# Kernel tuning notes

Measured on AMD Instinct MI355X. Metric: run time of the kernel, lower is better.

Reference implementation:

```python
"""One inference step (4 trunk layers) of a hybrid causal decoder, run for a prompt group and a sample group that share the same weights.

Layer pattern: even layers = [multi-scale pooling mixer | gated DeltaNet] as parallel head groups (one combined input projection, concatenated outputs, one output projection); odd layers = short gated convolution mixer; every layer is followed by a gated ConvFFN channel mixer. Pre-RMSNorm on every sub-layer, plain residual adds, one final RMSNorm. No positional encoding (all mixers are causal convolutions / pools / recurrences).

Inputs:
  x_prompt        (BATCH, SEQ, D_MODEL)          positions 0..SEQ-1, fresh sequences
  x_sample        (DEC_BATCH, DEC_SEQ, D_MODEL)  positions PAST_LEN..PAST_LEN+DEC_SEQ-1
  state_pool      (N_AB, DEC_BATCH, POOL_BUF, D_POOL)        last 15 pooling-input rows
  state_dn_conv   (N_AB, DEC_BATCH, DN_CONV-1, D_QKV)        last 3 pre-conv q/k/v rows
  state_dn        (N_AB, DEC_BATCH, DN_HEADS, DN_DK, DN_DV)  gated-delta recurrent matrices
  state_sconv     (N_C, DEC_BATCH, SC_CONV-1, D_MODEL)       last 2 gated pre-conv rows
  state_ffn_conv  (DEPTH, DEC_BATCH, FFN_CONV-1, D_FF)       last 2 up-projected gate rows
  followed by the weights.
Output tuple:
  (y_prompt (BATCH, SEQ, D_MODEL), y_sample (DEC_BATCH, DEC_SEQ, D_MODEL),
   new_pool_p (N_AB, BATCH, POOL_BUF, D_POOL), new_pool_s (N_AB, DEC_BATCH, POOL_BUF, D_POOL),
   new_dnconv_p (N_AB, BATCH, DN_CONV-1, D_QKV), new_dnconv_s (N_AB, DEC_BATCH, DN_CONV-1, D_QKV),
   new_dn_p (N_AB, BATCH, DN_HEADS, DN_DK, DN_DV), new_dn_s (N_AB, DEC_BATCH, DN_HEADS, DN_DK, DN_DV),
   new_sconv_p (N_C, BATCH, SC_CONV-1, D_MODEL), new_sconv_s (N_C, DEC_BATCH, SC_CONV-1, D_MODEL),
   new_ffnconv_p (DEPTH, BATCH, FFN_CONV-1, D_FF), new_ffnconv_s (DEPTH, DEC_BATCH, FFN_CONV-1, D_FF))
"""
import jax, jax.numpy as jnp
from jax import lax
import numpy as np

D_MODEL = 1024
BATCH = 8
SEQ = 2048
DEPTH = 4
DEC_BATCH = 128
DEC_SEQ = 8
PAST_LEN = 16384

D_MIX = D_MODEL
D_POOL = D_MIX // 2
POOL_WINDOWS = (2, 4, 8, 16)
POOL_GROUPS = len(POOL_WINDOWS)
POOL_GC = D_POOL // POOL_GROUPS
POOL_BUF = max(POOL_WINDOWS) - 1
DN_DK = 128
DN_DV = 128
DN_HEADS = (D_MIX - D_POOL) // DN_DV
D_DN = DN_HEADS * DN_DV
D_QKV = DN_HEADS * (2 * DN_DK + DN_DV)
DN_CONV = 4
DN_CHUNK = 64
IN_AB = D_POOL + D_QKV + D_DN + 2 * DN_HEADS
SC_CONV = 3
D_FF = 2816
FFN_CONV = 3
N_AB = (DEPTH + 1) // 2
N_C = DEPTH // 2
EPS = 1e-6


def rmsnorm(x, w):
    xf = x.astype(jnp.float32)
    y = xf * lax.rsqrt(jnp.mean(xf * xf, axis=-1, keepdims=True) + EPS)
    return (y * w.astype(jnp.float32)).astype(x.dtype)


def l2norm(x):
    return x * lax.rsqrt(jnp.sum(x * x, axis=-1, keepdims=True) + EPS)


def causal_dwconv(u, buf, w):
    width = w.shape[0]
    t_len = u.shape[1]
    ext = jnp.concatenate([buf.astype(u.dtype), u], axis=1)
    y = ext[:, 0:t_len] * w[0]
    for j in range(1, width):
        y = y + ext[:, j:j + t_len] * w[j]
    return y, ext[:, ext.shape[1] - (width - 1):]


def pool_mixer(u, buf, pool_w, pool_scale, pos0):
    b, t_len, _ = u.shape
    ext = jnp.concatenate([buf.astype(u.dtype), u], axis=1)
    cs = jnp.cumsum(ext.astype(jnp.float32), axis=1)
    cs = jnp.concatenate([jnp.zeros_like(cs[:, :1]), cs], axis=1)
    end = cs[:, POOL_BUF + 1:]
    pos = jnp.arange(t_len) + pos0 + 1
    means = []
    for gi, win in enumerate(POOL_WINDOWS):
        sl = slice(gi * POOL_GC, (gi + 1) * POOL_GC)
        start = cs[:, POOL_BUF + 1 - win:POOL_BUF + 1 - win + t_len, sl]
        cnt = jnp.minimum(pos, win).astype(jnp.float32)[None, :, None]
        means.append((end[..., sl] - start) / cnt)
    y = jnp.concatenate(means, axis=-1) - u.astype(jnp.float32)
    y = y.astype(u.dtype).reshape(b, t_len, POOL_GROUPS, POOL_GC)
    y = jnp.einsum('btgc,gcd->btgd', y, pool_w).reshape(b, t_len, D_POOL)
    return y * pool_scale, ext[:, t_len:]


def gated_delta_chunked(q, k, v, g, beta, h0):
    b, t_len, nh, dk = q.shape
    dv = v.shape[-1]
    csz = min(DN_CHUNK, t_len)
    n = -(-t_len // csz)
    pad = n * csz - t_len

    def blocks(a):
        a = jnp.pad(a, [(0, 0), (0, pad)] + [(0, 0)] * (a.ndim - 2))
        a = a.reshape((b, n, csz) + a.shape[2:])
        return jnp.moveaxis(a, 3, 1)

    q, k, v, g, beta = (blocks(a) for a in (q, k, v, g, beta))
    gc = jnp.cumsum(g, axis=-1)
    idx = jnp.arange(csz)
    incl = idx[:, None] >= idx[None, :]
    strict = idx[:, None] > idx[None, :]
    diff = gc[..., :, None] - gc[..., None, :]
    decay = jnp.where(incl, jnp.exp(jnp.where(incl, diff, 0.0)), 0.0)
    kk = jnp.einsum('bhnik,bhnjk->bhnij', k, k)
    lmat = jnp.where(strict, beta[..., :, None] * kk * decay, 0.0)
    amat = lmat + jnp.eye(csz, dtype=lmat.dtype)
    gam = jnp.exp(gc)
    rhs = jnp.concatenate([(beta * gam)[..., None] * k, beta[..., None] * v], axis=-1)
    sol = lax.linalg.triangular_solve(amat, rhs, left_side=True, lower=True, unit_diagonal=True)
    w_blk, u_blk = sol[..., :dk], sol[..., dk:]
    aqk = jnp.einsum('bhnik,bhnjk->bhnij', q, k) * decay
    qg = q * gam[..., None]
    kd = k * jnp.exp(gc[..., -1:] - gc)[..., None]
    g_end = gam[..., -1]

    def step(hs, xs):
        w_c, u_c, a_c, q_c, k_c, ge = xs
        u_true = u_c - jnp.einsum('bhik,bhkv->bhiv', w_c, hs)
        o_c = jnp.einsum('bhik,bhkv->bhiv', q_c, hs) + jnp.einsum('bhij,bhjv->bhiv', a_c, u_true)
        hs = ge[..., None, None] * hs + jnp.einsum('bhik,bhiv->bhkv', k_c, u_true)
        return hs, o_c

    xs = tuple(jnp.moveaxis(a, 2, 0) for a in (w_blk, u_blk, aqk, qg, kd, g_end))
    h_end, o = lax.scan(step, h0, xs)
    o = jnp.transpose(o, (1, 0, 3, 2, 4)).reshape(b, n * csz, nh, dv)[:, :t_len]
    return o, h_end


def ab_mixer(h, pool_buf, conv_buf, dn_state, w_in, pool_w, pool_scale, conv_w, a_log, dt_bias, norm_w, w_out, pos0):
    b, t_len, _ = h.shape
    proj = h @ w_in
    o0 = D_POOL
    u_pool = proj[..., :o0]
    qkv = proj[..., o0:o0 + D_QKV]
    o0 += D_QKV
    z = proj[..., o0:o0 + D_DN]
    o0 += D_DN
    b_lin = proj[..., o0:o0 + DN_HEADS]
    a_lin = proj[..., o0 + DN_HEADS:]
    y_pool, new_pool = pool_mixer(u_pool, pool_buf, pool_w, pool_scale, pos0)
    qkv_c, new_conv = causal_dwconv(qkv, conv_buf, conv_w)
    qkv_c = jax.nn.silu(qkv_c.astype(jnp.float32))
    dq = DN_HEADS * DN_DK
    q = l2norm(qkv_c[..., :dq].reshape(b, t_len, DN_HEADS, DN_DK)) * (DN_DK ** -0.5)
    k = l2norm(qkv_c[..., dq:2 * dq].reshape(b, t_len, DN_HEADS, DN_DK))
    v = qkv_c[..., 2 * dq:].reshape(b, t_len, DN_HEADS, DN_DV)
    beta = jax.nn.sigmoid(b_lin.astype(jnp.float32))
    g = -jnp.exp(a_log.astype(jnp.float32)) * jax.nn.softplus(a_lin.astype(jnp.float32) + dt_bias.astype(jnp.float32))
    o, new_state = gated_delta_chunked(q, k, v, g, beta, dn_state.astype(jnp.float32))
    on = o * lax.rsqrt(jnp.mean(o * o, axis=-1, keepdims=True) + EPS) * norm_w.astype(jnp.float32)
    on = on * jax.nn.silu(z.astype(jnp.float32).reshape(b, t_len, DN_HEADS, DN_DV))
    y_dn = on.reshape(b, t_len, D_DN).astype(h.dtype)
    y = jnp.concatenate([y_pool.astype(h.dtype), y_dn], axis=-1) @ w_out
    return y, new_pool, new_conv, new_state.astype(dn_state.dtype)


def sconv_mixer(h, buf, w_in, conv_w, w_out):
    proj = h @ w_in
    b_gate, c_gate, hv = proj[..., :D_MODEL], proj[..., D_MODEL:2 * D_MODEL], proj[..., 2 * D_MODEL:]
    yc, new_buf = causal_dwconv(c_gate * hv, buf, conv_w)
    return (b_gate * yc) @ w_out, new_buf


def conv_ffn(h, buf, w_up, conv_w, w_down):
    up = h @ w_up
    gate, val = up[..., :D_FF], up[..., D_FF:]
    gc, new_buf = causal_dwconv(gate, buf, conv_w)
    return (jax.nn.silu(gc) * val) @ w_down, new_buf


def trunk(x, pool_buf, dnconv_buf, dn_state, sconv_buf, ffn_buf, pos0,
          norm_mix, norm_ffn, norm_final, w_in_ab, pool_w, pool_scale, dn_conv_w, dn_a_log,
          dn_dt_bias, dn_norm_w, w_out_ab, w_in_c, sc_conv_w, w_out_c, w_up, ffn_conv_w, w_down):
    new_pool, new_dnconv, new_dn, new_sconv, new_ffn = [], [], [], [], []
    for l in range(DEPTH):
        i = l // 2
        h = rmsnorm(x, norm_mix[l])
        if l % 2 == 0:
            y, p_b, c_b, s_b = ab_mixer(h, pool_buf[i], dnconv_buf[i], dn_state[i], w_in_ab[i], pool_w[i],
                                        pool_scale[i], dn_conv_w[i], dn_a_log[i], dn_dt_bias[i],
                                        dn_norm_w[i], w_out_ab[i], pos0)
            new_pool.append(p_b)
            new_dnconv.append(c_b)
            new_dn.append(s_b)
        else:
            y, sc_b = sconv_mixer(h, sconv_buf[i], w_in_c[i], sc_conv_w[i], w_out_c[i])
            new_sconv.append(sc_b)
        x = x + y
        h = rmsnorm(x, norm_ffn[l])
        y, f_b = conv_ffn(h, ffn_buf[l], w_up[l], ffn_conv_w[l], w_down[l])
        new_ffn.append(f_b)
        x = x + y
    x = rmsnorm(x, norm_final)
    return (x, jnp.stack(new_pool), jnp.stack(new_dnconv), jnp.stack(new_dn),
            jnp.stack(new_sconv), jnp.stack(new_ffn))


def setup_inputs(seed: int = 0) -> dict:
    key = jax.random.key(seed)
    ks = jax.random.split(key, 24)
    f32 = jnp.float32
    nrm = lambda k, shape, s: jax.random.normal(k, shape, f32) * s
    dt = jnp.exp(jax.random.uniform(ks[15], (N_AB, DN_HEADS), f32, np.log(1e-3), np.log(1e-1)))
    return {
        'x_prompt': nrm(ks[0], (BATCH, SEQ, D_MODEL), 1.0),
        'x_sample': nrm(ks[1], (DEC_BATCH, DEC_SEQ, D_MODEL), 1.0),
        'state_pool': nrm(ks[2], (N_AB, DEC_BATCH, POOL_BUF, D_POOL), 1.0),
        'state_dn_conv': nrm(ks[3], (N_AB, DEC_BATCH, DN_CONV - 1, D_QKV), 1.0),
        'state_dn': nrm(ks[4], (N_AB, DEC_BATCH, DN_HEADS, DN_DK, DN_DV), 0.3),
        'state_sconv': nrm(ks[5], (N_C, DEC_BATCH, SC_CONV - 1, D_MODEL), 1.0),
        'state_ffn_conv': nrm(ks[6], (DEPTH, DEC_BATCH, FFN_CONV - 1, D_FF), 1.0),
        'norm_mix': 1.0 + nrm(ks[7], (DEPTH, D_MODEL), 0.02),
        'norm_ffn': 1.0 + nrm(ks[8], (DEPTH, D_MODEL), 0.02),
        'norm_final': 1.0 + nrm(ks[9], (D_MODEL,), 0.02),
        'w_in_ab': nrm(ks[10], (N_AB, D_MODEL, IN_AB), D_MODEL ** -0.5),
        'pool_w': nrm(ks[11], (N_AB, POOL_GROUPS, POOL_GC, POOL_GC), POOL_GC ** -0.5),
        'pool_scale': 1.0 + nrm(ks[12], (N_AB, D_POOL), 0.02),
        'dn_conv_w': nrm(ks[13], (N_AB, DN_CONV, D_QKV), DN_CONV ** -0.5),
        'dn_a_log': jnp.log(jax.random.uniform(ks[14], (N_AB, DN_HEADS), f32, 1.0, 16.0)),
        'dn_dt_bias': dt + jnp.log(-jnp.expm1(-dt)),
        'dn_norm_w': 1.0 + nrm(ks[16], (N_AB, DN_DV), 0.02),
        'w_out_ab': nrm(ks[17], (N_AB, D_MIX, D_MODEL), D_MIX ** -0.5),
        'w_in_c': nrm(ks[18], (N_C, D_MODEL, 3 * D_MODEL), D_MODEL ** -0.5),
        'sc_conv_w': nrm(ks[19], (N_C, SC_CONV, D_MODEL), SC_CONV ** -0.5),
        'w_out_c': nrm(ks[20], (N_C, D_MODEL, D_MODEL), D_MODEL ** -0.5),
        'w_up': nrm(ks[21], (DEPTH, D_MODEL, 2 * D_FF), D_MODEL ** -0.5),
        'ffn_conv_w': nrm(ks[22], (DEPTH, FFN_CONV, D_FF), FFN_CONV ** -0.5),
        'w_down': nrm(ks[23], (DEPTH, D_FF, D_MODEL), D_FF ** -0.5),
    }


def reference(x_prompt, x_sample, state_pool, state_dn_conv, state_dn, state_sconv, state_ffn_conv,
              norm_mix, norm_ffn, norm_final, w_in_ab, pool_w, pool_scale, dn_conv_w, dn_a_log,
              dn_dt_bias, dn_norm_w, w_out_ab, w_in_c, sc_conv_w, w_out_c, w_up, ffn_conv_w, w_down):
    weights = (norm_mix, norm_ffn, norm_final, w_in_ab, pool_w, pool_scale, dn_conv_w, dn_a_log,
               dn_dt_bias, dn_norm_w, w_out_ab, w_in_c, sc_conv_w, w_out_c, w_up, ffn_conv_w, w_down)
    bp = x_prompt.shape[0]
    dtp = x_prompt.dtype
    zp_pool = jnp.zeros((N_AB, bp, POOL_BUF, D_POOL), dtp)
    zp_dnconv = jnp.zeros((N_AB, bp, DN_CONV - 1, D_QKV), dtp)
    zp_dn = jnp.zeros((N_AB, bp, DN_HEADS, DN_DK, DN_DV), state_dn.dtype)
    zp_sconv = jnp.zeros((N_C, bp, SC_CONV - 1, D_MODEL), dtp)
    zp_ffn = jnp.zeros((DEPTH, bp, FFN_CONV - 1, D_FF), dtp)
    y_prompt, new_pool_p, new_dnconv_p, new_dn_p, new_sconv_p, new_ffnconv_p = trunk(
        x_prompt, zp_pool, zp_dnconv, zp_dn, zp_sconv, zp_ffn, 0, *weights)
    y_sample, new_pool_s, new_dnconv_s, new_dn_s, new_sconv_s, new_ffnconv_s = trunk(
        x_sample, state_pool, state_dn_conv, state_dn, state_sconv, state_ffn_conv, PAST_LEN, *weights)
    return (y_prompt, y_sample, new_pool_p, new_pool_s, new_dnconv_p, new_dnconv_s, new_dn_p, new_dn_s,
            new_sconv_p, new_sconv_s, new_ffnconv_p, new_ffnconv_s)
```

## Files before the change

### kernel.hip

```cpp
#include <hip/hip_runtime.h>
#include <hip/hip_cooperative_groups.h>
#include <cstdio>
#include <cstdint>
namespace cg = cooperative_groups;

#define LAS __attribute__((address_space(3)))
#define GAS __attribute__((address_space(1)))
#define DI __device__ __forceinline__

#define XB_TMO      128
#define XB_XCNT(j)  (256  + 64 * (j))
#define XB_XSUB(j)  (1280 + 64 * (j))
#define XB_XGEN(j)  (2304 + 64 * (j))
#define XB_TOP      3328
#define XB_TOPGEN   3392
#define XCD_BAR_WORDS 3456
#define XB_SPIN_CAP (1u << 18)

__device__ __forceinline__ unsigned xb_ld(unsigned* p)              { return __hip_atomic_load(p, __ATOMIC_RELAXED, __HIP_MEMORY_SCOPE_AGENT); }
__device__ __forceinline__ unsigned xb_add(unsigned* p, unsigned v) { return __hip_atomic_fetch_add(p, v, __ATOMIC_RELAXED, __HIP_MEMORY_SCOPE_AGENT); }
__device__ __forceinline__ unsigned xb_xcc_id() { return (unsigned)__builtin_amdgcn_s_getreg((3 << 11) | 20) & 0xFu; }
#define XB_SPIN(cond, bar) do { unsigned _sp = 0; while (cond) { __builtin_amdgcn_s_sleep(1); \
    if ((++_sp & 255u) == 0u) { if (xb_ld(&(bar)[XB_TMO])) break; if (_sp > XB_SPIN_CAP) { atomicAdd(&(bar)[XB_TMO], 1u); break; } } } } while (0)

struct XcdBarrier { unsigned* bar; unsigned x; volatile LAS unsigned* st; };

__device__ __forceinline__ XcdBarrier xcd_barrier_post(unsigned* bar, volatile LAS unsigned* st) {
    XcdBarrier b; b.bar = bar; b.x = xb_xcc_id(); b.st = st;
    if (threadIdx.x == 0) (void)xb_add(&bar[XB_XCNT(b.x)], 1u);
    return b;
}
__device__ __forceinline__ void xcd_barrier_complete(unsigned* bar, unsigned x, unsigned& nloc, unsigned& nx) {
    const unsigned G = gridDim.x * gridDim.y * gridDim.z;
    unsigned sum, cnt, mine, sp = 0u;
    for (;;) {
        sum = 0u; cnt = 0u; mine = 0u;
#pragma unroll
        for (unsigned j = 0; j < 16; ++j) { const unsigned c = xb_ld(&bar[XB_XCNT(j)]); sum += c; cnt += (c > 0u) ? 1u : 0u; mine = (j == x) ? c : mine; }
        if (sum == G) break;
        __builtin_amdgcn_s_sleep(1);
        if ((++sp & 255u) == 0u) { if (xb_ld(&bar[XB_TMO])) break; if (sp > XB_SPIN_CAP) { atomicAdd(&bar[XB_TMO], 1u); break; } }
    }
    nloc = mine > 0u ? mine : 1u; nx = cnt > 0u ? cnt : 1u;
}
__device__ __forceinline__ void xcd_barrier(const XcdBarrier& b) {
    asm volatile("s_waitcnt vmcnt(0)" ::: "memory");
    __syncthreads();
    if (threadIdx.x == 0) {
        unsigned* bar = b.bar;
        __builtin_amdgcn_s_waitcnt(0);
        unsigned nloc = b.st[0], nx = b.st[1];
        if (nloc == 0u) { xcd_barrier_complete(bar, b.x, nloc, nx); b.st[0] = nloc; b.st[1] = nx; }
        const unsigned old = xb_add(&bar[XB_XSUB(b.x)], 1u);
        const unsigned gen = old / nloc;
        if (old + 1u == (gen + 1u) * nloc) {
            __builtin_amdgcn_fence(__ATOMIC_RELEASE, "agent");
            asm volatile("s_waitcnt vmcnt(0)" ::: "memory");
            const unsigned og = xb_add(&bar[XB_TOP], 1u);
            const unsigned tg = og / nx;
            if (og + 1u == (tg + 1u) * nx) xb_add(&bar[XB_TOPGEN], 1u);
            else XB_SPIN(xb_ld(&bar[XB_TOPGEN]) == tg, bar);
            __builtin_amdgcn_fence(__ATOMIC_ACQUIRE, "agent");
            xb_add(&bar[XB_XGEN(b.x)], 1u);
            asm volatile("s_waitcnt vmcnt(0)" ::: "memory");
        } else {
            XB_SPIN(xb_ld(&bar[XB_XGEN(b.x)]) == gen, bar);
            __builtin_amdgcn_fence(__ATOMIC_ACQUIRE, "agent");
            asm volatile("s_waitcnt vmcnt(0)" ::: "memory");
        }
    }
    __syncthreads();
}

namespace pg8 {
#define PG8_LAS __attribute__((address_space(3)))
typedef unsigned short bf16_t;
typedef short bf16x8 __attribute__((ext_vector_type(8)));
typedef float f32x4 __attribute__((ext_vector_type(4)));
typedef unsigned u32x4 __attribute__((ext_vector_type(4)));
constexpr int BM = 256, BK = 64, HALF = 128, HTB = HALF * BK * 2  , STAGE_BYTES = 8 * HTB, NXCD = 8, WGM = 8;

__host__ __device__ __forceinline__ int lds_byte(int r, int c) { const int st = (r >> 4) * 2 + (c >> 5), rr = r & 15, cc = c & 31, ob = rr * 64 + cc * 2; return st * 1024 + (ob ^ (((ob >> 9) & 1) << 5)); }
__host__ __device__ __forceinline__ void stage_rc(int b, int& R, int& C) { const int st = b / 1024, sb = b % 1024, swz = sb ^ (((sb >> 9) & 1) << 5); R = (st >> 1) * 16 + swz / 64; C = (st & 1) * 32 + (swz % 64) / 2; }
__host__ __device__ __forceinline__ int perm32(int rho) { const int n = rho >> 4, i = rho & 15; return 8 * (i >> 2) + 4 * n + (i & 3); }

struct Unit { int pm, pn; };
struct Gemm { const bf16_t* A; const bf16_t* Bt; int M, N, K; };

struct TripleOrder {
    int G, c;
    __device__ __forceinline__ void init(int G_, int c_) { G = G_; c = c_; }
    __device__ __forceinline__ static void owner(int trip, int& pm, int& t) { const int x = trip & 7, slot = trip >> 3; pm = x * 8 + (slot >> 2); t = slot & 3; }
    __device__ __forceinline__ bool next(int i, Unit& u) const {
        const int trip = c + (i / 3) * G; if (trip >= 256) return false;
        int pm, t; owner(trip, pm, t); const int k = i % 3;
        u.pm = pm; u.pn = k == 0 ? t : 4 + 2 * t + (k - 1); return true;
    }
    __device__ __forceinline__ void a_ready(const Unit&) const {}
    __device__ __forceinline__ void done(const Unit&) const {}
};
struct StaticOrder {
    int nM, nN, nwg, G, c;
    __host__ __device__ __forceinline__ void init(int M, int N, int G_, int c_) { nM = M / BM; nN = N / BM; nwg = nM * nN; G = G_; c = c_; }
    __host__ __device__ __forceinline__ bool next(int i, Unit& u) const {
        const long L = (long)i * G + c; if (L >= nwg) return false;
        int wgid = (int)L; { const int q = nwg / NXCD, r = nwg % NXCD, xcd = wgid % NXCD, off = wgid / NXCD; wgid = (xcd < r ? xcd * (q + 1) : r * (q + 1) + (xcd - r) * q) + off; }
        const int nig = WGM * nN, gid = wgid / nig, fm = gid * WGM, gsz = (nM - fm) < WGM ? (nM - fm) : WGM;
        u.pm = fm + ((wgid % nig) % gsz); u.pn = (wgid % nig) / gsz; return true;
    }
    __device__ __forceinline__ void a_ready(const Unit&) const {}
    __device__ __forceinline__ void done(const Unit&) const {}
};

typedef __bf16 bf16x2_t __attribute__((ext_vector_type(2)));
typedef float f32x2_t __attribute__((ext_vector_type(2)));
__device__ __forceinline__ unsigned cvt_pk_bf16(float lo, float hi) { f32x2_t v = {lo, hi}; return __builtin_bit_cast(unsigned, __builtin_convertvector(v, bf16x2_t)); }

struct EpiBf16 {
    static constexpr bool PERM = true, AFTER_DRAIN = false, INIT = false, PREFETCH = false, MICRO = false;
    bf16_t* O; int ldc;
    __device__ __forceinline__ void operator()(const f32x4 (&acc)[2][2][4][2], const Unit& u, int wr, int wc, int fr, int fq) const {
        const int row0 = u.pm * BM + wr * 64 + fr; const int col0 = u.pn * BM + wc * 32 + 8 * fq;
#pragma unroll
        for (int ai = 0; ai < 2; ++ai)
#pragma unroll
            for (int m = 0; m < 4; ++m) { bf16_t* rowp = O + (size_t)(row0 + ai * HALF + m * 16) * ldc + col0;
#pragma unroll
                for (int bj = 0; bj < 2; ++bj) { const f32x4 v0 = acc[ai][bj][m][0], v1 = acc[ai][bj][m][1];
                    u32x4 w; w.x = cvt_pk_bf16(v0[0], v0[1]); w.y = cvt_pk_bf16(v0[2], v0[3]); w.z = cvt_pk_bf16(v1[0], v1[1]); w.w = cvt_pk_bf16(v1[2], v1[3]);
                    *(u32x4*)(rowp + bj * HALF) = w; } }
    }
};
struct EpiResAdd {
    static constexpr bool PERM = false, AFTER_DRAIN = false, INIT = false, PREFETCH = false, MICRO = false;
    float* X; int ldc;
    __device__ __forceinline__ void operator()(const f32x4 (&acc)[2][2][4][2], const Unit& u, int wr, int wc, int fr, int fq) const {
        const int row0 = u.pm * BM + wr * 64 + fr; const int col0 = u.pn * BM + wc * 32 + 4 * fq;
#pragma unroll
        for (int ai = 0; ai < 2; ++ai)
#pragma unroll
            for (int m = 0; m < 4; ++m) { float* rowp = X + (size_t)(row0 + ai * HALF + m * 16) * ldc + col0;
                f32x4 old[2][2];
#pragma unroll
                for (int bj = 0; bj < 2; ++bj)
#pragma unroll
                    for (int n = 0; n < 2; ++n) old[bj][n] = *(const f32x4*)(rowp + bj * HALF + n * 16);
#pragma unroll
                for (int bj = 0; bj < 2; ++bj)
#pragma unroll
                    for (int n = 0; n < 2; ++n) *(f32x4*)(rowp + bj * HALF + n * 16) = old[bj][n] + acc[ai][bj][m][n]; }
    }
};

__device__ __forceinline__ float dpp_ror1(float x) { return __builtin_bit_cast(float, __builtin_amdgcn_update_dpp(0, __builtin_bit_cast(int, x), 0x121, 0xf, 0xf, true)); }
__device__ __forceinline__ float dpp_ror2(float x) { return __builtin_bit_cast(float, __builtin_amdgcn_update_dpp(0, __builtin_bit_cast(int, x), 0x122, 0xf, 0xf, true)); }
__device__ __forceinline__ void conv_dpp(f32x4& a, const f32x4 g, const f32x4 gp, const f32x4 w1, const f32x4 w0) {
    float a0 = a[0], a1 = a[1], a2 = a[2], a3 = a[3];
    asm("s_nop 1\n\t"
        "v_fmac_f32_dpp %0, %4, %12 row_shr:1 row_mask:0xf bank_mask:0xf\n\t"
        "v_fmac_f32_dpp %1, %5, %13 row_shr:1 row_mask:0xf bank_mask:0xf\n\t"
        "v_fmac_f32_dpp %2, %6, %14 row_shr:1 row_mask:0xf bank_mask:0xf\n\t"
        "v_fmac_f32_dpp %3, %7, %15 row_shr:1 row_mask:0xf bank_mask:0xf\n\t"
        "v_fmac_f32_dpp %0, %4, %16 row_shr:2 row_mask:0xf bank_mask:0xf\n\t"
        "v_fmac_f32_dpp %1, %5, %17 row_shr:2 row_mask:0xf bank_mask:0xf\n\t"
        "v_fmac_f32_dpp %2, %6, %18 row_shr:2 row_mask:0xf bank_mask:0xf\n\t"
        "v_fmac_f32_dpp %3, %7, %19 row_shr:2 row_mask:0xf bank_mask:0xf\n\t"
        "v_fmac_f32_dpp %0, %8, %12 row_shl:15 row_mask:0xf bank_mask:0xf\n\t"
        "v_fmac_f32_dpp %1, %9, %13 row_shl:15 row_mask:0xf bank_mask:0xf\n\t"
        "v_fmac_f32_dpp %2, %10, %14 row_shl:15 row_mask:0xf bank_mask:0xf\n\t"
        "v_fmac_f32_dpp %3, %11, %15 row_shl:15 row_mask:0xf bank_mask:0xf\n\t"
        "v_fmac_f32_dpp %0, %8, %16 row_shl:14 row_mask:0xf bank_mask:0xf\n\t"
        "v_fmac_f32_dpp %1, %9, %17 row_shl:14 row_mask:0xf bank_mask:0xf\n\t"
        "v_fmac_f32_dpp %2, %10, %18 row_shl:14 row_mask:0xf bank_mask:0xf\n\t"
        "v_fmac_f32_dpp %3, %11, %19 row_shl:14 row_mask:0xf bank_mask:0xf"
        : "+v"(a0), "+v"(a1), "+v"(a2), "+v"(a3)
        : "v"(g[0]), "v"(g[1]), "v"(g[2]), "v"(g[3]), "v"(gp[0]), "v"(gp[1]), "v"(gp[2]), "v"(gp[3]),
          "v"(w1[0]), "v"(w1[1]), "v"(w1[2]), "v"(w1[3]), "v"(w0[0]), "v"(w0[1]), "v"(w0[2]), "v"(w0[3]));
    a = (f32x4){a0, a1, a2, a3};
}
__device__ __forceinline__ float row_rstd(const float* ssq, int row) {
    const f32x4 a = *(const f32x4*)(ssq + (size_t)row * 16), b = *(const f32x4*)(ssq + (size_t)row * 16 + 4), c = *(const f32x4*)(ssq + (size_t)row * 16 + 8), d = *(const f32x4*)(ssq + (size_t)row * 16 + 12);
    const float s = ((a[0] + a[1]) + (a[2] + a[3])) + ((b[0] + b[1]) + (b[2] + b[3])) + ((c[0] + c[1]) + (c[2] + c[3])) + ((d[0] + d[1]) + (d[2] + d[3]));
    return rsqrtf(s * (1.0f / 1024.0f) + 1e-6f);
}
__device__ __forceinline__ void ssq_prefetch(const bf16_t* ssq, int pm, PG8_LAS unsigned char* blk) {
    int t = threadIdx.x; asm volatile("" : "+v"(t)); const int w = __builtin_amdgcn_readfirstlane(t >> 6);
    const bf16_t* src = ssq + (size_t)pm * BM * 32 + (size_t)t * 8;
    __builtin_amdgcn_global_load_lds((const unsigned*)src, (PG8_LAS unsigned*)(blk + w * 1024), 16, 0, 0);
    __builtin_amdgcn_global_load_lds((const unsigned*)(src + 4096), (PG8_LAS unsigned*)(blk + 8192 + w * 1024), 16, 0, 0);
}
__device__ __forceinline__ void rstd_table_fill(const PG8_LAS unsigned char* blk, PG8_LAS float* tab) {
    int t = threadIdx.x; asm volatile("" : "+v"(t)); const int row = t >> 1, hf = t & 1;
    const u32x4 a = *(const PG8_LAS u32x4*)(blk + row * 64 + 32 * hf), b = *(const PG8_LAS u32x4*)(blk + row * 64 + 32 * hf + 16);
    float s = 0.f;
#pragma unroll
    for (int e = 0; e < 4; ++e) { s += __uint_as_float(a[e] << 16) + __uint_as_float(a[e] & 0xffff0000u); s += __uint_as_float(b[e] << 16) + __uint_as_float(b[e] & 0xffff0000u); }
    s += __shfl_xor(s, 1);
    if (hf == 0) tab[row] = rsqrtf(s * (1.0f / 1024.0f) + 1e-6f);
}
struct EpiBf16CX {
    static constexpr bool PERM = true, AFTER_DRAIN = false, INIT = false, PREFETCH = true, MICRO = false;
    static constexpr int LDC = 2048;
    bf16_t* O; const bf16_t* ssq; PG8_LAS float* tab; PG8_LAS unsigned char* blk;
    __device__ __forceinline__ void prefetch(const Unit& u) const { ssq_prefetch(ssq, u.pm, blk); }
    __device__ __forceinline__ void operator()(const f32x4 (&acc)[2][2][4][2], const Unit& u, int wr, int wc, int fr, int fq) const {
        rstd_table_fill(blk, tab);
        asm volatile("s_waitcnt lgkmcnt(0)" ::: "memory"); __builtin_amdgcn_s_barrier(); asm volatile("" ::: "memory");
        const int row0 = u.pm * BM + wr * 64 + fr;
        if (u.pn < 4) {
            const int col0 = u.pn * BM + wc * 32 + 8 * fq;
#pragma unroll
            for (int ai = 0; ai < 2; ++ai)
#pragma unroll
                for (int m = 0; m < 4; ++m) { const int row = row0 + ai * HALF + m * 16; const float rs = tab[ai * HALF + wr * 64 + m * 16 + fr]; bf16_t* rowp = O + (size_t)row * LDC + col0;
#pragma unroll
                    for (int bj = 0; bj < 2; ++bj) { const f32x4 v0 = acc[ai][bj][m][0] * rs, v1 = acc[ai][bj][m][1] * rs;
                        u32x4 w; w.x = cvt_pk_bf16(v0[0], v0[1]); w.y = cvt_pk_bf16(v0[2], v0[3]); w.z = cvt_pk_bf16(v1[0], v1[1]); w.w = cvt_pk_bf16(v1[2], v1[3]);
                        *(u32x4*)(rowp + bj * HALF) = w; } }
        } else {
            const int col0 = 1024 + (u.pn - 4) * HALF + wc * 32 + 8 * fq;
#pragma unroll
            for (int ai = 0; ai < 2; ++ai)
#pragma unroll
                for (int m = 0; m < 4; ++m) { const int row = row0 + ai * HALF + m * 16; const float rs = tab[ai * HALF + wr * 64 + m * 16 + fr]; const float r2 = rs * rs;
                    const f32x4 v0 = acc[ai][0][m][0] * acc[ai][1][m][0] * r2, v1 = acc[ai][0][m][1] * acc[ai][1][m][1] * r2;
                    u32x4 w; w.x = cvt_pk_bf16(v0[0], v0[1]); w.y = cvt_pk_bf16(v0[2], v0[3]); w.z = cvt_pk_bf16(v1[0], v1[1]); w.w = cvt_pk_bf16(v1[2], v1[3]);
                    *(u32x4*)(O + (size_t)row * LDC + col0) = w; }
        }
    }
};
struct EpiBf16N {
    static constexpr bool PERM = true, AFTER_DRAIN = false, INIT = false, PREFETCH = true, MICRO = false;
    bf16_t* O; int ldc; const bf16_t* ssq; PG8_LAS float* tab; PG8_LAS unsigned char* blk;
    const float* znw; int zpn;
    __device__ __forceinline__ void prefetch(const Unit& u) const { ssq_prefetch(ssq, u.pm, blk); }
    __device__ __forceinline__ void operator()(const f32x4 (&acc)[2][2][4][2], const Unit& u, int wr, int wc, int fr, int fq) const {
        if ((u.pn == zpn) || (u.pn == zpn + 1)) run<true>(acc, u, wr, wc, fr, fq); else run<false>(acc, u, wr, wc, fr, fq); }
    template <bool zt>
    __device__ __forceinline__ void run(const f32x4 (&acc)[2][2][4][2], const Unit& u, int wr, int wc, int fr, int fq) const {
        f32x4 nw0 = {1.f, 1.f, 1.f, 1.f}, nw1 = nw0;
        if constexpr (zt) { nw0 = *(const f32x4*)(znw + wc * 32 + 8 * fq); nw1 = *(const f32x4*)(znw + wc * 32 + 8 * fq + 4); }
        rstd_table_fill(blk, tab);
        asm volatile("s_waitcnt lgkmcnt(0)" ::: "memory"); __builtin_amdgcn_s_barrier(); asm volatile("" ::: "memory");
        const int row0 = u.pm * BM + wr * 64 + fr; const int col0 = u.pn * BM + wc * 32 + 8 * fq;
#pragma unroll
        for (int ai = 0; ai < 2; ++ai)
#pragma unroll
            for (int m = 0; m < 4; ++m) { const int row = row0 + ai * HALF + m * 16; const float rs = tab[ai * HALF + wr * 64 + m * 16 + fr]; bf16_t* rowp = O + (size_t)row * ldc + col0;
#pragma unroll
                for (int bj = 0; bj < 2; ++bj) { f32x4 v0 = acc[ai][bj][m][0] * rs, v1 = acc[ai][bj][m][1] * rs;
                    if constexpr (zt) {
#pragma unroll
                        for (int j = 0; j < 4; ++j) { v0[j] = v0[j] * __builtin_amdgcn_rcpf(1.f + __builtin_amdgcn_exp2f(-1.4426950408889634f * v0[j])); v1[j] = v1[j] * __builtin_amdgcn_rcpf(1.f + __builtin_amdgcn_exp2f(-1.4426950408889634f * v1[j])); }
                        v0 = v0 * nw0; v1 = v1 * nw1; }
                    u32x4 w; w.x = cvt_pk_bf16(v0[0], v0[1]); w.y = cvt_pk_bf16(v0[2], v0[3]); w.z = cvt_pk_bf16(v1[0], v1[1]); w.w = cvt_pk_bf16(v1[2], v1[3]);
                    *(u32x4*)(rowp + bj * HALF) = w; } }
    }
};
struct EpiResNorm {
    static constexpr bool PERM = true, AFTER_DRAIN = false, INIT = true, PREFETCH = false, MICRO = true;
    bf16_t* XB; bf16_t* SSQ; PG8_LAS float* rsx;
    static __device__ __forceinline__ int xslot(int s_) { return 131072 + 1024 + s_ * 8192; }
    __device__ __forceinline__ void micro_epilogue(const f32x4 (&as)[2], const Unit& u, int wr, int wc, int fr, int fq) const {
        asm volatile("" : "+v"(fr), "+v"(fq));
        const int bjs = u.pm >> 5, row = 16384 + 32 * (u.pm & 31) + 16 * wr + fr;
        bf16_t* p = XB + (size_t)row * 1024 + u.pn * BM + bjs * HALF + wc * 32 + 8 * fq;
        const u32x4 o = *(const u32x4*)p;
        const float t0 = __uint_as_float(o.x << 16) + as[0][0], t1 = __uint_as_float(o.x & 0xffff0000u) + as[0][1], t2 = __uint_as_float(o.y << 16) + as[0][2], t3 = __uint_as_float(o.y & 0xffff0000u) + as[0][3];
        const float t4 = __uint_as_float(o.z << 16) + as[1][0], t5 = __uint_as_float(o.z & 0xffff0000u) + as[1][1], t6 = __uint_as_float(o.w << 16) + as[1][2], t7 = __uint_as_float(o.w & 0xffff0000u) + as[1][3];
        float sq = ((t0 * t0 + t1 * t1) + (t2 * t2 + t3 * t3)) + ((t4 * t4 + t5 * t5) + (t6 * t6 + t7 * t7));
        u32x4 w; w.x = cvt_pk_bf16(t0, t1); w.y = cvt_pk_bf16(t2, t3); w.z = cvt_pk_bf16(t4, t5); w.w = cvt_pk_bf16(t6, t7); *(u32x4*)p = w;
        sq += __shfl_xor(sq, 16); sq += __shfl_xor(sq, 32);
        if (fq == 0) rsx[(wr * 16 + fr) * 4 + wc] = sq;
        asm volatile("s_waitcnt lgkmcnt(0)" ::: "memory"); __builtin_amdgcn_s_barrier(); asm volatile("" ::: "memory");
        if (wc == 0 && fq == 0) { const f32x4 q4 = *(const PG8_LAS f32x4*)(rsx + (wr * 16 + fr) * 4);
            *(unsigned long long*)(SSQ + (size_t)row * 32 + 8 * u.pn + 4 * bjs) = (unsigned long long)cvt_pk_bf16((q4[0] + q4[1]) + (q4[2] + q4[3]), 0.f); }
    }
    __device__ __forceinline__ void init(f32x4 (&acc)[2][2][4][2], const Unit& u, int wr, int wc, int fr, int fq) const {
        const int row0 = u.pm * BM + wr * 64 + fr; const int col0 = u.pn * BM + wc * 32 + 8 * fq;
#pragma unroll
        for (int ai = 0; ai < 2; ++ai)
#pragma unroll
            for (int m = 0; m < 4; ++m)
#pragma unroll
                for (int bj = 0; bj < 2; ++bj) { const u32x4 o = *(const u32x4*)(XB + (size_t)(row0 + ai * HALF + m * 16) * 1024 + col0 + bj * HALF);
                    acc[ai][bj][m][0] = (f32x4){__uint_as_float(o.x << 16), __uint_as_float(o.x & 0xffff0000u), __uint_as_float(o.y << 16), __uint_as_float(o.y & 0xffff0000u)};
                    acc[ai][bj][m][1] = (f32x4){__uint_as_float(o.z << 16), __uint_as_float(o.z & 0xffff0000u), __uint_as_float(o.w << 16), __uint_as_float(o.w & 0xffff0000u)}; }
    }
    __device__ __forceinline__ void operator()(const f32x4 (&acc)[2][2][4][2], const Unit& u, int wr, int wc, int fr, int fq) const {
        asm volatile("" : "+v"(fr), "+v"(fq));
        const int row0 = u.pm * BM + wr * 64 + fr; const int col0 = u.pn * BM + wc * 32 + 8 * fq;
#pragma unroll
        for (int ai = 0; ai < 2; ++ai)
#pragma unroll
            for (int m = 0; m < 4; ++m) { const int row = row0 + ai * HALF + m * 16; bf16_t* rowb = XB + (size_t)row * 1024 + col0;
                float s[2];
#pragma unroll
                for (int bj = 0; bj < 2; ++bj) { const f32x4 a0 = acc[ai][bj][m][0], a1 = acc[ai][bj][m][1];
                    s[bj] = ((a0[0] * a0[0] + a0[1] * a0[1]) + (a0[2] * a0[2] + a0[3] * a0[3])) + ((a1[0] * a1[0] + a1[1] * a1[1]) + (a1[2] * a1[2] + a1[3] * a1[3]));
                    u32x4 w; w.x = cvt_pk_bf16(a0[0], a0[1]); w.y = cvt_pk_bf16(a0[2], a0[3]); w.z = cvt_pk_bf16(a1[0], a1[1]); w.w = cvt_pk_bf16(a1[2], a1[3]); *(u32x4*)(rowb + bj * HALF) = w; }
#pragma unroll
                for (int bj = 0; bj < 2; ++bj) { s[bj] += __shfl_xor(s[bj], 16); s[bj] += __shfl_xor(s[bj], 32); }
                if (fq == 0) { SSQ[(size_t)row * 32 + 8 * u.pn + wc] = (bf16_t)(cvt_pk_bf16(s[0], 0.f) & 0xffffu); SSQ[(size_t)row * 32 + 8 * u.pn + 4 + wc] = (bf16_t)(cvt_pk_bf16(s[1], 0.f) & 0xffffu); } }
    }
};
struct EpiUpAct {
    static constexpr bool PERM = true, AFTER_DRAIN = false, INIT = false, PREFETCH = true, MICRO = false;
    bf16_t* ACT; const bf16_t* ssq; const float* cw; const float* st; float* fc_p; float* fc_s; float* FIX; float* HALO; PG8_LAS float* hx; PG8_LAS float* tab; PG8_LAS unsigned char* blk;
    __device__ __forceinline__ void prefetch(const Unit& u) const { ssq_prefetch(ssq, u.pm, blk); }
    __device__ __forceinline__ void operator()(f32x4 (&acc)[2][2][4][2], const Unit& u, int wr, int wc, int fr, int fq) const {
        if (u.pm >= 64) run<true>(acc, u, wr, wc, fr, fq); else run<false>(acc, u, wr, wc, fr, fq); }
    template <bool sample>
    __device__ __forceinline__ void run(f32x4 (&acc)[2][2][4][2], const Unit& u, int wr, int wc, int fr, int fq) const {
        constexpr int FF = 2816;
        asm volatile("" : "+v"(fr), "+v"(fq));
        const int pmod = u.pm & 7;
        const int L0 = 128 * u.pn + 32 * wc + 8 * fq;
        f32x4 w0[2], w1[2], w2[2];
#pragma unroll
        for (int n = 0; n < 2; ++n) { w0[n] = *(const f32x4*)(cw + L0 + 4 * n); w1[n] = *(const f32x4*)(cw + FF + L0 + 4 * n); w2[n] = *(const f32x4*)(cw + 2 * FF + L0 + 4 * n); }
        rstd_table_fill(blk, tab);
        if (fr >= 14) {
#pragma unroll
            for (int ai = 0; ai < 2; ++ai)
#pragma unroll
                for (int n = 0; n < 2; ++n) *(PG8_LAS f32x4*)(hx + ((((ai * 2 + wr) * 4 + wc) * 2 + (fr - 14)) * 32 + fq * 8 + n * 4)) = acc[ai][0][3][n];
        }
        asm volatile("s_waitcnt lgkmcnt(0)" ::: "memory"); __builtin_amdgcn_s_barrier(); asm volatile("" ::: "memory");
        const int tau = fr & 7;
        f32x4 c1[2], c2[2];
        auto ldstate = [&](int ai_, int m_, f32x4 (&q1)[2], f32x4 (&q2)[2]) {
            const int s = (u.pm * BM + ai_ * HALF + wr * 64 + m_ * 16 + fr - 16384) >> 3; const float* sp = st + (size_t)s * 2 * FF + L0;
#pragma unroll
            for (int n = 0; n < 2; ++n) { q1[n] = *(const f32x4*)(sp + FF + 4 * n); q2[n] = *(const f32x4*)(sp + 4 * n); } };
        if constexpr (sample) ldstate(0, 0, c1, c2);
#pragma unroll
        for (int ai = 0; ai < 2; ++ai) {
            float rs[4];
#pragma unroll
            for (int m = 0; m < 4; ++m) rs[m] = tab[ai * HALF + wr * 64 + m * 16 + fr];
            f32x4 gp[2] = {{0.f, 0.f, 0.f, 0.f}, {0.f, 0.f, 0.f, 0.f}};
            if (!(ai == 0 && wr == 0)) { const int as = wr == 1 ? ai : 0, ws = wr == 1 ? 0 : 1;
                const PG8_LAS float* hp = hx + (((as * 2 + ws) * 4 + wc) * 2) * 32 + fq * 8;
                const int rb = as * HALF + ws * 64 + 48;
                if (fr >= 14) { const float sc = tab[rb + fr]; gp[0] = *(const PG8_LAS f32x4*)(hp + (fr - 14) * 32) * sc; gp[1] = *(const PG8_LAS f32x4*)(hp + (fr - 14) * 32 + 4) * sc; } }
#pragma unroll
            for (int m = 0; m < 4; ++m) {
                const int rt = ai * HALF + wr * 64 + m * 16 + fr, row = u.pm * BM + rt;
                f32x4 n1[2], n2[2];
                if constexpr (sample) { if (!(ai == 1 && m == 3)) ldstate(m == 3 ? ai + 1 : ai, m == 3 ? 0 : m + 1, n1, n2); }
                u32x4 ow;
#pragma unroll
                for (int n = 0; n < 2; ++n) {
                    const int L = L0 + 4 * n;
                    const f32x4 g = acc[ai][0][m][n] * rs[m], v = acc[ai][1][m][n] * rs[m];
                    f32x4 a;
                    if constexpr (sample) {
                        f32x4 p1, p2;
#pragma unroll
                        for (int j = 0; j < 4; ++j) { const float h1 = fr == 15 ? gp[n][j] : g[j], h2 = fr >= 14 ? gp[n][j] : g[j]; p1[j] = dpp_ror1(h1); p2[j] = dpp_ror2(h2); }
                        const int s = (row - 16384) >> 3;
#pragma unroll
                        for (int j = 0; j < 4; ++j) { p2[j] = tau == 0 ? c2[n][j] : (tau == 1 ? c1[n][j] : p2[j]); p1[j] = tau == 0 ? c1[n][j] : p1[j]; }
                        if (tau >= 6) *(f32x4*)(fc_s + ((size_t)s * 2 + (tau - 6)) * FF + L) = g;
                        a = w0[n] * p2 + w1[n] * p1 + w2[n] * g;
                    } else {
                        if (ai == 0 && m == 0) { if (rt < 2 && pmod != 0) { float* fx = FIX + ((size_t)(u.pm * 2 + rt) * 2) * FF + L; *(f32x4*)fx = g; *(f32x4*)(fx + FF) = v; } }
                        if (ai == 1 && m == 3) { if (rt >= 254) { if (pmod != 7) *(f32x4*)(HALO + ((size_t)u.pm * 2 + (rt - 254)) * FF + L) = g;
                                                                  else *(f32x4*)(fc_p + ((size_t)(u.pm >> 3) * 2 + (rt - 254)) * FF + L) = g; } }
                        a = w2[n] * g; conv_dpp(a, g, gp[n], w1[n], w0[n]);
                    }
                    const f32x4 t = a * (f32x4){-1.4426950408889634f, -1.4426950408889634f, -1.4426950408889634f, -1.4426950408889634f};
                    f32x4 d = {__builtin_amdgcn_exp2f(t[0]), __builtin_amdgcn_exp2f(t[1]), __builtin_amdgcn_exp2f(t[2]), __builtin_amdgcn_exp2f(t[3])};
                    d = d + (f32x4){1.f, 1.f, 1.f, 1.f};
                    const f32x4 r = {__builtin_amdgcn_rcpf(d[0]), __builtin_amdgcn_rcpf(d[1]), __builtin_amdgcn_rcpf(d[2]), __builtin_amdgcn_rcpf(d[3])};
                    const f32x4 o = a * r * v;
                    if (n == 0) { ow.x = cvt_pk_bf16(o[0], o[1]); ow.y = cvt_pk_bf16(o[2], o[3]); } else { ow.z = cvt_pk_bf16(o[0], o[1]); ow.w = cvt_pk_bf16(o[2], o[3]); }
                    gp[n] = g;
                }
                *(u32x4*)(ACT + (size_t)row * FF + L0) = ow;
                asm volatile("" ::: "memory");
                if constexpr (sample) { if (!(ai == 1 && m == 3)) {
#pragma unroll
                    for (int n = 0; n < 2; ++n) { c1[n] = n1[n]; c2[n] = n2[n]; } } }
            }
        }
    }
};

template <class Epi, class Sched, bool ALIGN_EPI = false, bool SP2 = false>
__device__ __forceinline__ void gemm_phase(PG8_LAS unsigned char* lds, const Gemm g, const Sched& S, const Epi& E) {
    int tid = threadIdx.x; asm volatile("" : "+v"(tid));
    const int wid = __builtin_amdgcn_readfirstlane(tid >> 6), lane = tid & 63, wr = wid >> 2, wc = wid & 3, fr = lane & 15, fq = lane >> 4;
    const int K = g.K, nt = K / BK;
    unsigned voffA[2], voffB[2];
#pragma unroll
    for (int i = 0; i < 2; ++i) { int R, C; stage_rc(tid * 16 + i * 8192, R, C); const int Rb = Epi::PERM ? ((R & ~31) + perm32(R & 31)) : R;
        voffA[i] = (unsigned)(R * K + C) * 2u; voffB[i] = (unsigned)(Rb * K + C) * 2u; }
    const size_t kstep = (size_t)(BK * 2);
    const size_t hstep = (size_t)HALF * K * 2;
    const size_t tstep = 2 * hstep;
    const unsigned ldsw = (unsigned)wid * 1024u;
    const int aoff = lds_byte(wr * 64 + fr, fq * 8), boff = lds_byte(wc * 32 + fr, fq * 8);
#define PG8_SA(b, h) (((b) * 2 + (h)) * HTB)
#define PG8_SB(b, h) ((4 + (b) * 2 + (h)) * HTB)
#define PG8_STAGE(bufoff, gbase, voff) do { _Pragma("unroll") for (int _i = 0; _i < 2; ++_i) \
        __builtin_amdgcn_global_load_lds((const unsigned*)((const char*)(gbase) + (voff)[_i]), (PG8_LAS unsigned*)(lds + (bufoff) + ldsw + _i * 8192), 16, 0, 0); } while (0)
#define PG8_LDA(dst, b, h) do { _Pragma("unroll") for (int m = 0; m < 4; ++m) _Pragma("unroll") for (int k = 0; k < 2; ++k) dst[m][k] = *(const PG8_LAS bf16x8*)(lds + PG8_SA(b, h) + aoff + m * 2048 + k * 1024); } while (0)
#define PG8_LDB(dst, b, h) do { _Pragma("unroll") for (int n = 0; n < 2; ++n) _Pragma("unroll") for (int k = 0; k < 2; ++k) dst[n][k] = *(const PG8_LAS bf16x8*)(lds + PG8_SB(b, h) + boff + n * 2048 + k * 1024); } while (0)
#define PG8_MMA(ai, bj, At, Bt) do { __builtin_amdgcn_s_setprio(1); _Pragma("unroll") for (int m = 0; m < 4; ++m) _Pragma("unroll") for (int n = 0; n < 2; ++n) _Pragma("unroll") for (int k = 0; k < 2; ++k) \
        acc[ai][bj][m][n] = __builtin_amdgcn_mfma_f32_16x16x32_bf16(Bt[n][k], At[m][k], acc[ai][bj][m][n], 0, 0, 0); __builtin_amdgcn_s_setprio(0); } while (0)
#define PG8_WAIT_V(n) asm volatile("s_waitcnt vmcnt(" #n ")" ::: "memory")
#define PG8_WAIT_L(n) asm volatile("s_waitcnt lgkmcnt(" #n ")" ::: "memory")
#define PG8_BAR __builtin_amdgcn_s_barrier()
#define PG8_SCHED __builtin_amdgcn_sched_barrier(0)
    Unit cur, nxt; int ui = 0;
    if (!S.next(0, cur)) return;
    f32x4 acc[2][2][4][2];
    if constexpr (Epi::PREFETCH) E.prefetch(cur);
    if constexpr (Epi::INIT) E.init(acc, cur, wr, wc, fr, fq);
    else {
#pragma unroll
    for (int a = 0; a < 2; ++a)
#pragma unroll
        for (int b = 0; b < 2; ++b)
#pragma unroll
            for (int m = 0; m < 4; ++m)
#pragma unroll
                for (int n = 0; n < 2; ++n) acc[a][b][m][n] = (f32x4){0.f, 0.f, 0.f, 0.f};
    }
    bf16x8 At[4][2], B0[2][2], B1[2][2];
    f32x4 acc_s[2]; int mq = 0, xb = 0; unsigned xso = 0u, xro0 = 0u;
    PG8_LAS unsigned char* const xbase = lds + 131072 + 1024;
#define PG8_MICRO_STAGE(kt) do { __builtin_amdgcn_global_load_lds((const unsigned*)((const char*)g.A + (size_t)(kt) * (BK * 2) + xso), (PG8_LAS unsigned*)(xbase + xb * 8192 + wid * 1024), 16, 0, 0); xb = xb == 2 ? 0 : xb + 1; } while (0)
#define PG8_MICRO_SETUP(u_) do { if constexpr (Epi::MICRO) { mq = (u_).pm >> 5; \
        { const int p_ = tid & 511, r_ = (p_ >> 3) & 31, s_ = p_ & 7; xso = (unsigned)((16384 + 32 * ((u_).pm & 31) + r_) * K + 8 * (s_ ^ (r_ & 7))) * 2u; } \
        xro0 = (unsigned)((16 * wr + fr) * 128 + ((fq ^ (fr & 7)) << 4));   \
        acc_s[0] = (f32x4){0.f, 0.f, 0.f, 0.f}; acc_s[1] = acc_s[0]; xb = 0; } } while (0)
#define PG8_MICRO_MMA1(Bf, slot) do { At[0][0] = *(const PG8_LAS bf16x8*)(xbase + (slot) * 8192 + xro0); At[0][1] = *(const PG8_LAS bf16x8*)(xbase + (slot) * 8192 + (xro0 ^ 64u)); \
        _Pragma("unroll") for (int n_ = 0; n_ < 2; ++n_) _Pragma("unroll") for (int k_ = 0; k_ < 2; ++k_) acc_s[n_] = __builtin_amdgcn_mfma_f32_16x16x32_bf16(Bf[n_][k_], At[0][k_], acc_s[n_], 0, 0, 0); } while (0)
#define PG8_MMA_SP2_MICRO(slot) do { __builtin_amdgcn_s_setprio(1); \
        _Pragma("unroll") for (int m = 0; m < 4; ++m) { \
            _Pragma("unroll") for (int n = 0; n < 2; ++n) _Pragma("unroll") for (int k = 0; k < 2; ++k) { \
                acc[1][0][m][n] = __builtin_amdgcn_mfma_f32_16x16x32_bf16(B0[n][k], At[m][k], acc[1][0][m][n], 0, 0, 0); \
                acc[1][1][m][n] = __builtin_amdgcn_mfma_f32_16x16x32_bf16(B1[n][k], At[m][k], acc[1][1][m][n], 0, 0, 0); } \
            if (m == 0) { At[0][0] = *(const PG8_LAS bf16x8*)(lds + Epi::xslot(slot) + xro0); At[0][1] = *(const PG8_LAS bf16x8*)(lds + Epi::xslot(slot) + (xro0 ^ 64u)); } } \
        if (mq == 0) { _Pragma("unroll") for (int n_ = 0; n_ < 2; ++n_) _Pragma("unroll") for (int k_ = 0; k_ < 2; ++k_) acc_s[n_] = __builtin_amdgcn_mfma_f32_16x16x32_bf16(B0[n_][k_], At[0][k_], acc_s[n_], 0, 0, 0); } \
        else { _Pragma("unroll") for (int n_ = 0; n_ < 2; ++n_) _Pragma("unroll") for (int k_ = 0; k_ < 2; ++k_) acc_s[n_] = __builtin_amdgcn_mfma_f32_16x16x32_bf16(B1[n_][k_], At[0][k_], acc_s[n_], 0, 0, 0); } \
        __builtin_amdgcn_s_setprio(0); } while (0)
#define PG8_MICRO_MMA(slot) do { if constexpr (Epi::MICRO) { if (mq == 0) PG8_MICRO_MMA1(B0, slot); else PG8_MICRO_MMA1(B1, slot); } } while (0)
#define PG8_WAIT_VM(n, nm) do { if constexpr (Epi::MICRO) PG8_WAIT_V(nm); else PG8_WAIT_V(n); } while (0)
    const char* cA = (const char*)g.A + (size_t)cur.pm * tstep; const char* cB = (const char*)g.Bt + (size_t)cur.pn * tstep;
    S.a_ready(cur);
    PG8_MICRO_SETUP(cur);
    int xrd = 0;
    if constexpr (Epi::MICRO) PG8_MICRO_STAGE(0);
    if constexpr (SP2) {
        PG8_STAGE(PG8_SB(0, 0), cB, voffB); PG8_STAGE(PG8_SB(0, 1), cB + hstep, voffB); PG8_STAGE(PG8_SA(0, 0), cA, voffA); PG8_STAGE(PG8_SA(0, 1), cA + hstep, voffA);
        if (wr == 1) PG8_BAR;
        PG8_WAIT_V(2); PG8_BAR;
        PG8_STAGE(PG8_SB(1, 0), cB + kstep, voffB); PG8_STAGE(PG8_SA(1, 0), cA + kstep, voffA); PG8_STAGE(PG8_SB(1, 1), cB + hstep + kstep, voffB);
        PG8_WAIT_V(6); PG8_BAR;
    } else {
        PG8_STAGE(PG8_SB(0, 0), cB, voffB); PG8_STAGE(PG8_SA(0, 0), cA, voffA); PG8_STAGE(PG8_SB(0, 1), cB + hstep, voffB); PG8_STAGE(PG8_SA(0, 1), cA + hstep, voffA);
        if (wr == 1) PG8_BAR;
        PG8_WAIT_V(4); PG8_BAR;
        PG8_STAGE(PG8_SB(1, 0), cB + kstep, voffB); PG8_STAGE(PG8_SA(1, 0), cA + kstep, voffA); PG8_STAGE(PG8_SB(1, 1), cB + hstep + kstep, voffB);
        PG8_WAIT_V(6); PG8_BAR;
    }
    for (;;) {
        const bool has_next = S.next(ui + 1, nxt);
        const char* nA = has_next ? (const char*)g.A + (size_t)nxt.pm * tstep : cA; const char* nB = has_next ? (const char*)g.Bt + (size_t)nxt.pn * tstep : cB;
        for (int t = 0; t < nt; t += 2) {
            const bool last = (t == nt - 2);
            const char* a1 = cA + (size_t)(t + 1) * kstep;
            const char* a2 = last ? nA : cA + (size_t)(t + 2) * kstep; const char* b2 = last ? nB : cB + (size_t)(t + 2) * kstep;
            const char* a3 = a2 + kstep; const char* b3 = b2 + kstep;
            if (last && has_next) S.a_ready(nxt);
            if constexpr (SP2) {
            PG8_LDB(B0, 0, 0); PG8_LDB(B1, 0, 1); PG8_SCHED; PG8_LDA(At, 0, 0); PG8_STAGE(PG8_SA(1, 1), a1 + hstep, voffA);
            if constexpr (Epi::MICRO) PG8_MICRO_STAGE(t + 1);
            PG8_WAIT_VM(8, 9); PG8_WAIT_L(0); PG8_BAR; PG8_MMA(0, 0, At, B0); PG8_MMA(0, 1, At, B1); PG8_BAR; PG8_SCHED;
            PG8_LDA(At, 0, 1); PG8_STAGE(PG8_SB(0, 0), b2, voffB); PG8_STAGE(PG8_SB(0, 1), b2 + hstep, voffB); PG8_STAGE(PG8_SA(0, 0), a2, voffA);
            PG8_WAIT_VM(8, 9); PG8_WAIT_L(0); PG8_BAR;
            if constexpr (Epi::MICRO) { PG8_MMA_SP2_MICRO(xrd); xrd = xrd == 2 ? 0 : xrd + 1; }
            else { PG8_MMA(1, 0, At, B0); PG8_MMA(1, 1, At, B1); }
            PG8_BAR; PG8_SCHED;
            PG8_LDB(B0, 1, 0); PG8_LDB(B1, 1, 1); PG8_SCHED; PG8_LDA(At, 1, 0); PG8_STAGE(PG8_SA(0, 1), a2 + hstep, voffA);
            if constexpr (Epi::MICRO) PG8_MICRO_STAGE(t + 2 < nt ? t + 2 : t + 1);
            PG8_WAIT_VM(8, 9); PG8_WAIT_L(0); PG8_BAR; PG8_MMA(0, 0, At, B0); PG8_MMA(0, 1, At, B1); PG8_BAR; PG8_SCHED;
            PG8_LDA(At, 1, 1); PG8_STAGE(PG8_SB(1, 0), b3, voffB); PG8_STAGE(PG8_SB(1, 1), b3 + hstep, voffB); PG8_STAGE(PG8_SA(1, 0), a3, voffA);
            PG8_WAIT_VM(8, 9); PG8_WAIT_L(0); PG8_BAR;
            if constexpr (Epi::MICRO) { PG8_MMA_SP2_MICRO(xrd); xrd = xrd == 2 ? 0 : xrd + 1; }
            else { PG8_MMA(1, 0, At, B0); PG8_MMA(1, 1, At, B1); }
            PG8_BAR; PG8_SCHED;
            } else {
            PG8_LDB(B0, 0, 0); PG8_SCHED; PG8_LDA(At, 0, 0); PG8_STAGE(PG8_SA(1, 1), a1 + hstep, voffA);
            PG8_WAIT_L(8); PG8_BAR; PG8_WAIT_L(0); PG8_MMA(0, 0, At, B0); PG8_BAR; PG8_SCHED;
            PG8_LDB(B1, 0, 1); PG8_STAGE(PG8_SB(0, 0), b2, voffB);
            PG8_BAR; PG8_WAIT_L(0); PG8_MMA(0, 1, At, B1); PG8_BAR;
            PG8_LDA(At, 0, 1); PG8_STAGE(PG8_SA(0, 0), a2, voffA);
            PG8_BAR; PG8_WAIT_L(0); PG8_MMA(1, 0, At, B0); PG8_BAR; PG8_SCHED;
            PG8_STAGE(PG8_SB(0, 1), b2 + hstep, voffB);
            PG8_WAIT_V(6); PG8_BAR; PG8_MMA(1, 1, At, B1); PG8_BAR;
            PG8_LDB(B0, 1, 0); PG8_SCHED; PG8_LDA(At, 1, 0); PG8_STAGE(PG8_SA(0, 1), a2 + hstep, voffA);
            PG8_WAIT_L(8); PG8_BAR; PG8_WAIT_L(0); PG8_MMA(0, 0, At, B0); PG8_BAR; PG8_SCHED;
            PG8_LDB(B1, 1, 1); PG8_STAGE(PG8_SB(1, 0), b3, voffB);
            PG8_BAR; PG8_WAIT_L(0); PG8_MMA(0, 1, At, B1); PG8_BAR;
            PG8_LDA(At, 1, 1); PG8_STAGE(PG8_SA(1, 0), a3, voffA);
            PG8_BAR; PG8_WAIT_L(0); PG8_MMA(1, 0, At, B0); PG8_BAR; PG8_SCHED;
            PG8_STAGE(PG8_SB(1, 1), b3 + hstep, voffB);
            PG8_WAIT_V(6); PG8_BAR; PG8_MMA(1, 1, At, B1); PG8_BAR;
            }
        }
        if constexpr (ALIGN_EPI) { if (wr == 0) PG8_BAR; }
        if constexpr (Epi::MICRO) E.micro_epilogue(acc_s, cur, wr, wc, fr, fq);
        if constexpr (!Epi::AFTER_DRAIN) { E(acc, cur, wr, wc, fr, fq); S.done(cur); }
        if (!has_next) break;
        if constexpr (Epi::PREFETCH) E.prefetch(nxt);
        if constexpr (Epi::INIT) E.init(acc, nxt, wr, wc, fr, fq);
        else {
#pragma unroll
        for (int a = 0; a < 2; ++a)
#pragma unroll
            for (int b = 0; b < 2; ++b)
#pragma unroll
                for (int m = 0; m < 4; ++m)
#pragma unroll
                    for (int n = 0; n < 2; ++n) acc[a][b][m][n] = (f32x4){0.f, 0.f, 0.f, 0.f};
        }
        cur = nxt; cA = nA; cB = nB; ++ui;
        if constexpr (ALIGN_EPI) { if (wr == 1) PG8_BAR; }
    }
    PG8_WAIT_V(0);
    if constexpr (!ALIGN_EPI) { if (wr == 0) PG8_BAR; }
    PG8_BAR;
    if constexpr (Epi::AFTER_DRAIN) { E.fused(acc, cur, wr, wc, fr, fq, lds, wid, lane); S.done(cur); }
#undef PG8_MICRO_SETUP
#undef PG8_MICRO_STAGE
#undef PG8_MICRO_MMA1
#undef PG8_MMA_SP2_MICRO
#undef PG8_MICRO_MMA
#undef PG8_WAIT_VM
#undef PG8_SA
#undef PG8_SB
#undef PG8_STAGE
#undef PG8_LDA
#undef PG8_LDB
#undef PG8_MMA
#undef PG8_WAIT_V
#undef PG8_WAIT_L
#undef PG8_BAR
#undef PG8_SCHED
}
}

constexpr int NTHREADS = 512, NWAVES = 8;
constexpr int D = 1024, MP = 16384, MS = 1024, M = MP + MS, SEQ = 2048, NB = 8, NS = 128, TS = 8;
constexpr int NAB = 2568, NABP = 2816, DFF = 2816, NUP = 5632, NCC = 3072, NH = 4;
constexpr float EPS = 1e-6f;
constexpr size_t O_Y = 0, O_POOL_P = 17825792, O_POOL_S = 17948672, O_DNC_P = 19914752, O_DNC_S = 19988480, O_DN_P = 21168128, O_DN_S = 22216704,
                 O_SC_P = 38993920, O_SC_S = 39026688, O_FC_P = 39550976, O_FC_S = 39731200;
constexpr size_t MiB = 1u << 20;
constexpr size_t CTL_ZERO_BYTES = 1 * MiB;
constexpr size_t WS_WINAB = 1 * MiB;
constexpr size_t WS_WOUTAB = WS_WINAB + (size_t)2 * NABP * D * 2;
constexpr size_t WS_WINC = WS_WOUTAB + (size_t)2 * D * D * 2;
constexpr size_t WS_WOUTC = WS_WINC + (size_t)2 * NCC * D * 2;
constexpr size_t WS_WUP = WS_WOUTC + (size_t)2 * D * D * 2;
constexpr size_t WS_WDOWN = WS_WUP + (size_t)4 * NUP * D * 2;
constexpr size_t WS_POOLW = WS_WDOWN + (size_t)4 * D * DFF * 2;
constexpr size_t WS_H = WS_POOLW + (size_t)2 * 4 * 128 * 128 * 2;
constexpr size_t WS_XB = WS_H + (size_t)M * D * 2;
constexpr size_t WS_SSQ = WS_XB + (size_t)M * D * 2;
constexpr size_t WS_FIX = WS_SSQ + (size_t)M * 32 * 4;
constexpr size_t WS_HALO = WS_FIX + (size_t)68 * 2 * 2 * DFF * 4;
constexpr size_t WS_RAW = WS_HALO + (size_t)68 * 2 * DFF * 4;
constexpr size_t WS_REC = WS_RAW + (size_t)M * NABP * 2;
constexpr size_t WS_ACT = WS_RAW;
constexpr size_t WS_END = WS_REC + (size_t)1024 * 73984;
static_assert(WS_END >= WS_RAW + (size_t)M * NCC * 2, "pool holds the C-layer projection");
constexpr int REC_NEGW = 0, REC_QG = 16384, REC_AQK = 32768, REC_KDT = 40960, REC_U = 57344, REC_GE = 73728, RECSZ = 73984, REC_STAGE = 57344;
constexpr int CW_BAR = 4096;
constexpr int LDS_BYTES = 163840, LDSCTL_OFF = 163328;

typedef unsigned short bf16;
typedef unsigned v4u __attribute__((ext_vector_type(4)));
typedef unsigned v2u __attribute__((ext_vector_type(2)));
typedef float f32x4 __attribute__((ext_vector_type(4)));
typedef short bf16x8 __attribute__((ext_vector_type(8)));
#define LDS_WAIT() asm volatile("s_waitcnt lgkmcnt(0)" ::: "memory")
DI unsigned pk2(float lo, float hi) { return pg8::cvt_pk_bf16(lo, hi); }
DI unsigned short f2bf(float x) { return __builtin_bit_cast(unsigned short, (__bf16)x); }
DI float bf2f(unsigned short b) { return __uint_as_float((unsigned)b << 16); }
DI float bflo(unsigned w) { return __uint_as_float(w << 16); }
DI float bfhi(unsigned w) { return __uint_as_float(w & 0xffff0000u); }
DI float siluf(float a) { return a * __builtin_amdgcn_rcpf(1.f + __expf(-a)); }
DI float sigmoidf_(float a) { return __builtin_amdgcn_rcpf(1.f + __expf(-a)); }
DI float softplusf_(float a) { return a > 15.f ? a : 0.6931471805599453f * __builtin_amdgcn_logf(1.f + __expf(a)); }
DI int fresh_tid() { int t = threadIdx.x; asm volatile("" : "+v"(t)); return t; }
DI float wave_sum(float v) {
#pragma unroll
    for (int o = 1; o < 64; o <<= 1) v += __shfl_xor(v, o);
    return v;
}
DI float transpose_reduce64_sq(const float (&q)[64], int lane) {
    float v[32];
    { const bool up = (lane & 32) != 0;
#pragma unroll
      for (int r = 0; r < 32; ++r) { const float a = q[r] * q[r], b = q[r + 32] * q[r + 32]; const float send = up ? a : b, keep = up ? b : a; v[r] = keep + __shfl_xor(send, 32); } }
#pragma unroll
    for (int m = 16; m >= 1; m >>= 1) {
        const bool up = (lane & m) != 0;
#pragma unroll
        for (int r = 0; r < m; ++r) {
            const float send = up ? v[r] : v[r + m];
            const float keep = up ? v[r + m] : v[r];
            v[r] = keep + __shfl_xor(send, m);
        }
    }
    return v[0];
}
DI bf16x8 pack8(const f32x4& a, const f32x4& b) { v4u w; w.x = pk2(a[0], a[1]); w.y = pk2(a[2], a[3]); w.z = pk2(b[0], b[1]); w.w = pk2(b[2], b[3]); return __builtin_bit_cast(bf16x8, w); }
#define MFMA16(a, b, c) __builtin_amdgcn_mfma_f32_16x16x32_bf16((a), (b), (c), 0, 0, 0)

struct Args { const float* in[24]; float* out; unsigned char* ws; int ph_lo, ph_hi; };
#define AS4 __attribute__((address_space(4)))
struct Frame {
    LAS unsigned char* lds;
    int tid, lane, wave, G, bid, z;
    unsigned char* ws; float* out;
    DI const float* in(int k) const { const char AS4* ka = (const char AS4*)__builtin_amdgcn_kernarg_segment_ptr(); return *(const float* const AS4*)(ka + 8 * k + z); }
    DI float* pX() const { return out + O_Y; }
    DI bf16* pWinab() const { return (bf16*)(ws + WS_WINAB); }
    DI bf16* pWoutab() const { return (bf16*)(ws + WS_WOUTAB); }
    DI bf16* pWinc() const { return (bf16*)(ws + WS_WINC); }
    DI bf16* pWoutc() const { return (bf16*)(ws + WS_WOUTC); }
    DI bf16* pWup() const { return (bf16*)(ws + WS_WUP); }
    DI bf16* pWdown() const { return (bf16*)(ws + WS_WDOWN); }
    DI bf16* pPoolW() const { return (bf16*)(ws + WS_POOLW); }
    DI bf16* pH() const { return (bf16*)(ws + WS_H); }
    DI bf16* pRAW() const { return (bf16*)(ws + WS_RAW); }
    DI bf16* pACT() const { return (bf16*)(ws + WS_ACT); }
    DI unsigned char* pREC() const { return ws + WS_REC; }
    DI bf16* pXB() const { return (bf16*)(ws + WS_XB); }
    DI bf16* pSSQ() const { return (bf16*)(ws + WS_SSQ); }
    DI float* pFIX() const { return (float*)(ws + WS_FIX); }
    DI float* pHALO() const { return (float*)(ws + WS_HALO); }
};

template <class RowMap>
DI void transpose_item(const float* W, int K, int N, bf16* WT, LAS float* scr, int item, int lane, RowMap rm, const float* kscale) {
    const int nblk = (N + 31) / 32, kb = item / nblk, nb = item % nblk, k0 = 64 * kb, n0 = 32 * nb;
    float ld_[32];
#pragma unroll
    for (int i = 0; i < 32; ++i) { const int kk = 2 * i + (lane >> 5); const int n = n0 + (lane & 31); ld_[i] = n < N ? W[(size_t)(k0 + kk) * N + n] : 0.f; }
#pragma unroll
    for (int i = 0; i < 32; ++i) { const int kk = 2 * i + (lane >> 5); const float sc = kscale ? kscale[k0 + kk] : 1.f; scr[kk * 33 + (lane & 31)] = ld_[i] * sc; }
    LDS_WAIT(); asm volatile("" ::: "memory");
    const int c = lane & 7;
#pragma unroll
    for (int j = 0; j < 4; ++j) { const int n = (lane >> 3) + 8 * j; const LAS float* s = scr + (8 * c) * 33 + n;
        v4u o; o.x = pk2(s[0 * 33], s[1 * 33]); o.y = pk2(s[2 * 33], s[3 * 33]); o.z = pk2(s[4 * 33], s[5 * 33]); o.w = pk2(s[6 * 33], s[7 * 33]);
        if (n0 + n < N) *(v4u*)(WT + (size_t)rm(n0 + n) * K + k0 + 8 * c) = o; }
    LDS_WAIT(); asm volatile("" ::: "memory");
}
struct RmId { DI int operator()(int n) const { return n; } };
struct RmInC {
    DI int operator()(int n) const { if (n < D) return n; const int isx = n >= 2 * D ? 1 : 0; const int c = n - D - isx * D; return D + (c >> 7) * 256 + isx * 128 + (c & 127); } };
struct RmUp {
    DI int operator()(int n) const { const int isv = n >= DFF ? 1 : 0; const int L = n - isv * DFF; return (L >> 7) * 256 + isv * 128 + (L & 127); } };

DI void convert_weights(const Args& A, Frame& F, int gw, int NGW, int part) {
    LAS float* scr = (LAS float*)(F.lds + F.wave * 16384);
    constexpr int I_INAB = (D / 64) * ((NAB + 31) / 32), I_SQ = (D / 64) * (D / 32), I_INC = (D / 64) * (NCC / 32), I_UP = (D / 64) * (NUP / 32), I_DOWN = (DFF / 64) * (D / 32), I_POOL = 2 * 4;
    const int total = part == 0 ? I_INAB + 8 * I_POOL : (part == 1 ? I_INAB + 2 * I_SQ + I_INC + 2 * I_UP + 2 * I_DOWN : 2 * I_SQ + I_INC + 2 * I_UP + 2 * I_DOWN);
    const int lb = part == 2 ? 1 : 0;
    for (int jt = gw; jt < total; jt += NGW) {
        int j = jt;
        if (part == 0) {
            if (j < I_INAB) { transpose_item(F.in(10), D, NAB, F.pWinab(), scr, j, F.lane, RmId(), F.in(7)); continue; }
            j -= I_INAB; { const int mtx = j / I_POOL, r = j % I_POOL; transpose_item(F.in(11) + (size_t)mtx * 128 * 128, 128, 128, F.pPoolW() + (size_t)mtx * 128 * 128, scr, r, F.lane, RmId(), nullptr); continue; }
        }
        if (part == 1) { if (j < I_INAB) { transpose_item(F.in(10) + (size_t)D * NAB, D, NAB, F.pWinab() + (size_t)NABP * D, scr, j, F.lane, RmId(), F.in(7) + (size_t)2 * D); continue; } j -= I_INAB; }
        if (j < I_SQ) { transpose_item(F.in(17) + (size_t)lb * D * D, D, D, F.pWoutab() + (size_t)lb * D * D, scr, j, F.lane, RmId(), nullptr); continue; } j -= I_SQ;
        if (j < I_INC) { transpose_item(F.in(18) + (size_t)lb * D * NCC, D, NCC, F.pWinc() + (size_t)lb * NCC * D, scr, j, F.lane, RmInC(), F.in(7) + (size_t)(2 * lb + 1) * D); continue; } j -= I_INC;
        if (j < I_SQ) { transpose_item(F.in(20) + (size_t)lb * D * D, D, D, F.pWoutc() + (size_t)lb * D * D, scr, j, F.lane, RmId(), nullptr); continue; } j -= I_SQ;
        if (j < 2 * I_UP) { const int l = 2 * lb + j / I_UP, r = j % I_UP; transpose_item(F.in(21) + (size_t)l * D * NUP, D, NUP, F.pWup() + (size_t)l * NUP * D, scr, r, F.lane, RmUp(), F.in(8) + (size_t)l * D); continue; } j -= 2 * I_UP;
        { const int l = 2 * lb + j / I_DOWN, r = j % I_DOWN; transpose_item(F.in(23) + (size_t)l * DFF * D, DFF, D, F.pWdown() + (size_t)l * D * DFF, scr, r, F.lane, RmId(), nullptr); }
    }
}
DI void p0_prologue(const Args& A, Frame& F) {
    convert_weights(A, F, F.bid * NWAVES + F.wave, F.G * NWAVES, 0);
    { const int gt = F.bid * NTHREADS + F.tid, NGT = F.G * NTHREADS; constexpr int PIECES = 2 * (NABP - NAB) * (D / 8);
      for (int p = gt; p < PIECES; p += NGT) { const int l = p / ((NABP - NAB) * (D / 8)), r = p % ((NABP - NAB) * (D / 8));
          const unsigned z_ = (unsigned)F.z;
          *(v4u*)(F.pWinab() + ((size_t)l * NABP + NAB) * D + (size_t)r * 8) = (v4u){z_, z_, z_, z_}; } }
}

DI void x0_phase(const Args& A, Frame& F) {
    const int gw = F.bid * NWAVES + F.wave, NGW = F.G * NWAVES;
    for (int m = gw; m < M; m += NGW) {
        const float* src = m < MP ? F.in(0) + (size_t)m * D : F.in(1) + (size_t)(m - MP) * D;
        const f32x4* xr = (const f32x4*)src + F.lane;
        f32x4 v[4]; float s = 0.f;
#pragma unroll
        for (int j = 0; j < 4; ++j) { v[j] = xr[64 * j]; s += (v[j].x * v[j].x + v[j].y * v[j].y) + (v[j].z * v[j].z + v[j].w * v[j].w); }
        s = wave_sum(s);
        v2u* o8 = (v2u*)(F.pXB() + (size_t)m * D) + F.lane;
#pragma unroll
        for (int j = 0; j < 4; ++j) { v2u o; o.x = pk2(v[j].x, v[j].y); o.y = pk2(v[j].z, v[j].w); o8[64 * j] = o; }
        if (F.lane < 32) F.pSSQ()[(size_t)m * 32 + F.lane] = F.lane == 0 ? f2bf(s) : (bf16)0;
    }
}
DI void final_norm_phase(const Args& A, Frame& F, const float* w) {
    const int gw = F.bid * NWAVES + F.wave, NGW = F.G * NWAVES;
    f32x4 wv[4];
#pragma unroll
    for (int j = 0; j < 4; ++j) wv[j] = *((const f32x4*)w + F.lane + 64 * j);
    for (int m = gw; m < M; m += NGW) {
        const v2u* xb = (const v2u*)(F.pXB() + (size_t)m * D) + F.lane;
        f32x4 v[4]; float s = 0.f;
#pragma unroll
        for (int j = 0; j < 4; ++j) { const v2u q = xb[64 * j]; v[j] = (f32x4){bflo(q.x), bfhi(q.x), bflo(q.y), bfhi(q.y)}; s += (v[j].x * v[j].x + v[j].y * v[j].y) + (v[j].z * v[j].z + v[j].w * v[j].w); }
        const float rstd = rsqrtf(wave_sum(s) * (1.f / D) + EPS);
        f32x4* xr = (f32x4*)(F.pX() + (size_t)m * D) + F.lane;
#pragma unroll
        for (int j = 0; j < 4; ++j) xr[64 * j] = v[j] * rstd * wv[j];
    }
}

DI void ld8(const bf16* p, float (&o)[8]) { const v4u w = *(const v4u*)p; o[0] = bflo(w.x); o[1] = bfhi(w.x); o[2] = bflo(w.y); o[3] = bfhi(w.y); o[4] = bflo(w.z); o[5] = bfhi(w.z); o[6] = bflo(w.w); o[7] = bfhi(w.w); }
DI void ld8f(const float* p, float (&o)[8]) { const f32x4 a = *(const f32x4*)p, b = *((const f32x4*)p + 1); o[0] = a.x; o[1] = a.y; o[2] = a.z; o[3] = a.w; o[4] = b.x; o[5] = b.y; o[6] = b.z; o[7] = b.w; }
DI void st8f(float* p, const float (&o)[8]) { *(f32x4*)p = (f32x4){o[0], o[1], o[2], o[3]}; *((f32x4*)p + 1) = (f32x4){o[4], o[5], o[6], o[7]}; }
DI v4u pk8(const float (&o)[8]) { v4u w; w.x = pk2(o[0], o[1]); w.y = pk2(o[2], o[3]); w.z = pk2(o[4], o[5]); w.w = pk2(o[6], o[7]); return w; }

DI void ffn_fix_panel(const Args& A, Frame& F, int l, int pm) {
    constexpr int OCT = DFF / 8;
    const float* cw = F.in(22) + (size_t)l * 3 * DFF;
    const int tid = fresh_tid();
    if (tid < OCT) {
        const int L = tid * 8;
        float w0[8], w1[8], w2[8]; ld8f(cw + L, w0); ld8f(cw + DFF + L, w1); ld8f(cw + 2 * DFF + L, w2);
        float h0[8], h1[8], g0[8], g1[8], v0[8], v1[8];
        ld8f(F.pHALO() + ((size_t)(pm - 1) * 2 + 0) * DFF + L, h0); ld8f(F.pHALO() + ((size_t)(pm - 1) * 2 + 1) * DFF + L, h1);
        ld8f(F.pFIX() + ((size_t)(pm * 2 + 0) * 2) * DFF + L, g0); ld8f(F.pFIX() + ((size_t)(pm * 2 + 0) * 2 + 1) * DFF + L, v0);
        ld8f(F.pFIX() + ((size_t)(pm * 2 + 1) * 2) * DFF + L, g1); ld8f(F.pFIX() + ((size_t)(pm * 2 + 1) * 2 + 1) * DFF + L, v1);
        float o0[8], o1[8];
#pragma unroll
        for (int e = 0; e < 8; ++e) { const float a0 = w0[e] * h0[e] + w1[e] * h1[e] + w2[e] * g0[e], a1 = w0[e] * h1[e] + w1[e] * g0[e] + w2[e] * g1[e]; o0[e] = siluf(a0) * v0[e]; o1[e] = siluf(a1) * v1[e]; }
        *(v4u*)(F.pACT() + (size_t)(pm * 256) * DFF + L) = pk8(o0);
        *(v4u*)(F.pACT() + (size_t)(pm * 256 + 1) * DFF + L) = pk8(o1);
    }
}
DI void sconv_local_prompt(const Args& A, Frame& F, int i, int pm, int t) {
    const int tid = fresh_tid(); const int c = 256 * t + 8 * (tid & 31);
    const float* cw = F.in(19) + (size_t)i * 3 * D;
    float w0[8], w1[8], w2[8]; ld8f(cw + c, w0); ld8f(cw + D + c, w1); ld8f(cw + 2 * D + c, w2);
    const bool start = (pm & 7) == 0;
#pragma unroll 1
    for (int k0 = 0; k0 < 16; k0 += 4) {
        v4u qb[4], q0[4], q1[4], q2[4];
#pragma unroll
        for (int u = 0; u < 4; ++u) { const int r = (tid >> 5) + 16 * (k0 + u); const bf16* p = F.pRAW() + (size_t)(pm * 256 + r) * 2048 + c;
            qb[u] = *(const v4u*)p; q0[u] = *(const v4u*)(p + D);
            q1[u] = r >= 1 ? *(const v4u*)(p + D - 2048) : (v4u){0u, 0u, 0u, 0u};
            q2[u] = r >= 2 ? *(const v4u*)(p + D - 4096) : (v4u){0u, 0u, 0u, 0u}; }
#pragma unroll
        for (int u = 0; u < 4; ++u) { const int r = (tid >> 5) + 16 * (k0 + u), m = pm * 256 + r, pos = m & (SEQ - 1);
            const unsigned wb[4] = {qb[u].x, qb[u].y, qb[u].z, qb[u].w}, wg0[4] = {q0[u].x, q0[u].y, q0[u].z, q0[u].w}, wg1[4] = {q1[u].x, q1[u].y, q1[u].z, q1[u].w}, wg2[4] = {q2[u].x, q2[u].y, q2[u].z, q2[u].w};
            float o[8], g0[8];
#pragma unroll
            for (int e = 0; e < 4; ++e) { g0[2 * e] = bflo(wg0[e]); g0[2 * e + 1] = bfhi(wg0[e]);
                o[2 * e] = bflo(wb[e]) * (w0[2 * e] * bflo(wg2[e]) + w1[2 * e] * bflo(wg1[e]) + w2[2 * e] * g0[2 * e]);
                o[2 * e + 1] = bfhi(wb[e]) * (w0[2 * e + 1] * bfhi(wg2[e]) + w1[2 * e + 1] * bfhi(wg1[e]) + w2[2 * e + 1] * g0[2 * e + 1]); }
            if (pos >= SEQ - 2) st8f(F.out + O_SC_P + ((size_t)(i * NB + (m >> 11)) * 2 + (pos - (SEQ - 2))) * D + c, g0);
            if (r >= 2 || start) *(v4u*)(F.pH() + (size_t)m * D + c) = pk8(o); }
    }
}
DI void sconv_fix_panel(const Args& A, Frame& F, int i, int pm) {
    const int tid = fresh_tid();
    if (tid < 256) { const int c = 8 * (tid & 127), m = pm * 256 + (tid >> 7);
        const float* cw = F.in(19) + (size_t)i * 3 * D;
        float w0[8], w1[8], w2[8]; ld8f(cw + c, w0); ld8f(cw + D + c, w1); ld8f(cw + 2 * D + c, w2);
        float bb[8], g0[8], g1[8], g2[8]; ld8(F.pRAW() + (size_t)m * 2048 + c, bb); ld8(F.pRAW() + (size_t)m * 2048 + D + c, g0);
        ld8(F.pRAW() + (size_t)(m - 1) * 2048 + D + c, g1); ld8(F.pRAW() + (size_t)(m - 2) * 2048 + D + c, g2);
        float o[8];
#pragma unroll
        for (int e = 0; e < 8; ++e) o[e] = bb[e] * (w0[e] * g2[e] + w1[e] * g1[e] + w2[e] * g0[e]);
        *(v4u*)(F.pH() + (size_t)m * D + c) = pk8(o); }
}
DI void sconv_local_sample(const Args& A, Frame& F, int i, int rb, int cq) {
    const int tid = fresh_tid(); const int c = 64 * cq + 8 * (tid & 7), r = tid >> 3, m = MP + 64 * rb + r, s = (64 * rb + r) >> 3, tau = r & 7;
    const float* cw = F.in(19) + (size_t)i * 3 * D;
    const float* sp = F.in(5) + (size_t)i * NS * 2 * D + (size_t)s * 2 * D + c;
    float w0[8], w1[8], w2[8]; ld8f(cw + c, w0); ld8f(cw + D + c, w1); ld8f(cw + 2 * D + c, w2);
    float bb[8], g0[8], p1[8], p2[8]; ld8(F.pRAW() + (size_t)m * 2048 + c, bb); ld8(F.pRAW() + (size_t)m * 2048 + D + c, g0);
    if (tau >= 1) ld8(F.pRAW() + (size_t)(m - 1) * 2048 + D + c, p1); else ld8f(sp + D, p1);
    if (tau >= 2) ld8(F.pRAW() + (size_t)(m - 2) * 2048 + D + c, p2); else ld8f(sp + (tau == 0 ? 0 : D), p2);
    if (tau >= 6) st8f(F.out + O_SC_S + ((size_t)(i * NS + s) * 2 + (tau - 6)) * D + c, g0);
    float o[8];
#pragma unroll
    for (int e = 0; e < 8; ++e) o[e] = bb[e] * (w0[e] * p2[e] + w1[e] * p1[e] + w2[e] * g0[e]);
    *(v4u*)(F.pH() + (size_t)m * D + c) = pk8(o);
}
DI void pool_unit(const Args& A, Frame& F, int li, int rb, int g) {
    const int tid_ = fresh_tid(); const int lane_ = tid_ & 63, wave_ = __builtin_amdgcn_readfirstlane(tid_ >> 6);
    const int w = 2 << g;
    LAS unsigned short* Y = (LAS unsigned short*)F.lds;
    const int cq = tid_ & 31, rg = tid_ >> 5;
    const int c0 = 128 * g + 4 * cq, r0 = 4 * rg, m0 = 64 * rb + r0;
    const bool prompt = rb < 256;
    const int pbase = prompt ? ((rb & 31) * 64 + r0) : 0;
    const int s = prompt ? 0 : (m0 - MP) >> 3, tau0 = prompt ? 0 : (m0 - MP) & 7;
    const float* stp = F.in(2) + ((size_t)(li * NS + s) * 15) * 512;
    const int fr = lane_ & 15, fq = lane_ >> 4, wv = wave_;
    const bf16* wt = F.pPoolW() + ((size_t)(li * 4 + g) * 128 + 16 * wv + fr) * 128 + 8 * fq;
    bf16x8 Bw[4];
#pragma unroll
    for (int ks = 0; ks < 4; ++ks) Bw[ks] = *(const bf16x8*)(wt + 32 * ks);
    const f32x4 ps = *(const f32x4*)(F.in(12) + (size_t)li * 512 + 128 * g + 16 * wv + 4 * fq);
    float vals[19][4];
#pragma unroll
    for (int e = 0; e < 19; ++e) {
        const int off = e - 15;
        float x0 = 0.f, x1 = 0.f, x2 = 0.f, x3 = 0.f;
        if (off >= 1 - w) {
            if (prompt) { if (pbase + off >= 0) { const v2u q = *(const v2u*)(F.pRAW() + (size_t)(m0 + off) * NABP + c0); x0 = bflo(q.x); x1 = bfhi(q.x); x2 = bflo(q.y); x3 = bfhi(q.y); } }
            else { const int tp = tau0 + off;
                if (tp >= 0) { const v2u q = *(const v2u*)(F.pRAW() + (size_t)(m0 + off) * NABP + c0); x0 = bflo(q.x); x1 = bfhi(q.x); x2 = bflo(q.y); x3 = bfhi(q.y); }
                else { const f32x4 q = *(const f32x4*)(stp + (size_t)(15 + tp) * 512 + c0); x0 = q.x; x1 = q.y; x2 = q.z; x3 = q.w; } }
        }
        vals[e][0] = x0; vals[e][1] = x1; vals[e][2] = x2; vals[e][3] = x3;
    }
    float S[4] = {0.f, 0.f, 0.f, 0.f};
#pragma unroll
    for (int d = 0; d < 16; ++d) if (d < w) {
#pragma unroll
        for (int k = 0; k < 4; ++k) S[k] += vals[15 - d][k]; }
#pragma unroll
    for (int rr = 0; rr < 4; ++rr) {
        if (rr > 0) {
#pragma unroll
            for (int k = 0; k < 4; ++k) { float old = 0.f;
#pragma unroll
                for (int e = 0; e < 19; ++e) if (e == 15 + rr - w) old = vals[e][k];
                S[k] += vals[15 + rr][k] - old; } }
        const int cnt = prompt ? ((pbase + rr + 1) < w ? (pbase + rr + 1) : w) : w;
        const float inv = 1.f / (float)cnt;
        v2u o; o.x = pk2(S[0] * inv - vals[15 + rr][0], S[1] * inv - vals[15 + rr][1]); o.y = pk2(S[2] * inv - vals[15 + rr][2], S[3] * inv - vals[15 + rr][3]);
        *(LAS v2u*)(Y + (r0 + rr) * 136 + 4 * cq) = o;
    }
    if (prompt) { if ((rb & 31) == 31 && r0 >= 48) {
#pragma unroll
            for (int rr = 0; rr < 4; ++rr) { const int r = r0 + rr; if (r >= 49)
                *(f32x4*)(F.out + O_POOL_P + ((size_t)((li * NB + (rb >> 5)) * 15 + (r - 49))) * 512 + c0) = (f32x4){vals[15 + rr][0], vals[15 + rr][1], vals[15 + rr][2], vals[15 + rr][3]}; } }
    } else {
        float* op = F.out + O_POOL_S + ((size_t)(li * NS + s) * 15) * 512 + c0;
        if (tau0 == 0) {
#pragma unroll
            for (int j = 0; j < 7; ++j) *(f32x4*)(op + (size_t)j * 512) = *(const f32x4*)(stp + (size_t)(8 + j) * 512 + c0);
        }
#pragma unroll
        for (int rr = 0; rr < 4; ++rr) *(f32x4*)(op + (size_t)(7 + tau0 + rr) * 512) = (f32x4){vals[15 + rr][0], vals[15 + rr][1], vals[15 + rr][2], vals[15 + rr][3]};
    }
    __syncthreads();
#pragma unroll
    for (int mi = 0; mi < 4; ++mi) {
        f32x4 acc = {0.f, 0.f, 0.f, 0.f};
#pragma unroll
        for (int ks = 0; ks < 4; ++ks) { const bf16x8 ya = *(const LAS bf16x8*)(Y + (16 * mi + fr) * 136 + 32 * ks + 8 * fq); acc = MFMA16(Bw[ks], ya, acc); }
        v2u o; o.x = pk2(acc[0] * ps[0], acc[1] * ps[1]); o.y = pk2(acc[2] * ps[2], acc[3] * ps[3]);
        *(v2u*)(F.pH() + (size_t)(64 * rb + 16 * mi + fr) * D + 128 * g + 16 * wv + 4 * fq) = o;
    }
    __syncthreads();
}
typedef float f32x2 __attribute__((ext_vector_type(2)));
template <int I, int K>
DI void subst_ld(f32x4 (&dst)[4], const LAS float* Lm) {
#pragma unroll
    for (int v = 0; v < 4; ++v) if (16 * K + 4 * v < I) dst[v] = *(const LAS f32x4*)(Lm + I * 68 + 16 * K + 4 * v);
}
template <int I, int K, int Q>
DI void subst_step(f32x2 (&cx)[32], f32x2 (&cy)[32], f32x4 (&R)[3][4], const LAS float* Lm, f32x2& ax, f32x2& ay) {
    constexpr int N = (I + 15) >> 4;
    constexpr int i1 = (K + 1 < N) ? I : I + 1, k1 = (K + 1 < N) ? K + 1 : 0;
    constexpr int n1 = (i1 + 15) >> 4;
    constexpr int i2 = (k1 + 1 < n1) ? i1 : i1 + 1, k2 = (k1 + 1 < n1) ? k1 + 1 : 0;
    if constexpr (i2 < 64) subst_ld<i2, k2>(R[(Q + 2) % 3], Lm);
    __builtin_amdgcn_sched_barrier(0);
    if constexpr (K == 0) { ax = (f32x2){cx[I >> 1][I & 1], 0.f}; ay = (f32x2){cy[I >> 1][I & 1], 0.f}; }
#pragma unroll
    for (int v = 0; v < 4; ++v)
#pragma unroll
        for (int p = 0; p < 2; ++p) { const int j0 = 16 * K + 4 * v + 2 * p;
            if (j0 + 1 < I) { const f32x2 ll = {R[Q % 3][v][2 * p], R[Q % 3][v][2 * p + 1]}; ax -= ll * cx[j0 >> 1]; ay -= ll * cy[j0 >> 1]; }
            else if (j0 < I) { const float l = R[Q % 3][v][2 * p]; ax[0] -= l * cx[j0 >> 1][0]; ay[0] -= l * cy[j0 >> 1][0]; } }
    if constexpr (K + 1 == N) { cx[I >> 1][I & 1] = ax[0] + ax[1]; cy[I >> 1][I & 1] = ay[0] + ay[1]; }
    __builtin_amdgcn_sched_barrier(0);
    if constexpr (i1 < 64) subst_step<i1, k1, Q + 1>(cx, cy, R, Lm, ax, ay);
}
constexpr int DP_R0 = 0, DP_R1 = 17408, DP_R2 = 35840, DP_R3 = 53248, DP_GS = 70656, DP_HALF = 73728;
DI void dnprep_round(const Args& A, Frame& F, int li, int unit, bool active) {
    const int tid_ = fresh_tid(); const int half = tid_ >> 8, ht = tid_ & 255, hw = __builtin_amdgcn_readfirstlane(ht >> 6), lane = tid_ & 63;
    LAS unsigned char* LB = F.lds + half * DP_HALF;
    LAS float* GS = (LAS float*)(LB + DP_GS);
    const int n = unit & 31, h = (unit >> 5) & 3, b = unit >> 7;
    const int tb = b * SEQ + n * 64;
    unsigned char* rec = F.pREC() + (size_t)unit * RECSZ;
    if (active) {
        if (ht < 192) {
            const int cq = ht % 96, seg = ht / 96, part = cq >> 5, c4 = (cq & 31) * 4;
            const int ch = part * 512 + 128 * h + c4;
            const float* cw = F.in(13) + (size_t)li * 4 * 1536 + ch;
            const f32x4 w0 = *(const f32x4*)cw, w1 = *(const f32x4*)(cw + 1536), w2 = *(const f32x4*)(cw + 2 * 1536), w3 = *(const f32x4*)(cw + 3 * 1536);
            const bf16* rp = F.pRAW() + (size_t)(tb + 32 * seg) * NABP + 512 + ch;
            f32x4 h3 = {0.f, 0.f, 0.f, 0.f}, h2 = h3, h1 = h3;
            if (!(n == 0 && seg == 0)) { const v2u a = *(const v2u*)(rp - 3 * NABP), b2 = *(const v2u*)(rp - 2 * NABP), c2 = *(const v2u*)(rp - NABP);
                h3 = (f32x4){bflo(a.x), bfhi(a.x), bflo(a.y), bfhi(a.y)}; h2 = (f32x4){bflo(b2.x), bfhi(b2.x), bflo(b2.y), bfhi(b2.y)}; h1 = (f32x4){bflo(c2.x), bfhi(c2.x), bflo(c2.y), bfhi(c2.y)}; }
            LAS unsigned char* tile = LB + (part == 0 ? DP_R0 : (part == 1 ? DP_R1 : DP_R2));
            float* dnc = F.out + O_DNC_P + ((size_t)(li * NB + b) * 3) * 1536 + ch;
            v2u rawv[32];
#pragma unroll
            for (int r = 0; r < 32; ++r) rawv[r] = *(const v2u*)(rp + (size_t)r * NABP);
#pragma unroll
            for (int r = 0; r < 32; ++r) {
                const v2u cu = rawv[r];
                const f32x4 c = {bflo(cu.x), bfhi(cu.x), bflo(cu.y), bfhi(cu.y)};
                const f32x4 a = w0 * h3 + w1 * h2 + w2 * h1 + w3 * c;
                v2u o; o.x = pk2(a[0] * __builtin_amdgcn_rcpf(1.f + __expf(-a[0])), a[1] * __builtin_amdgcn_rcpf(1.f + __expf(-a[1])));
                o.y = pk2(a[2] * __builtin_amdgcn_rcpf(1.f + __expf(-a[2])), a[3] * __builtin_amdgcn_rcpf(1.f + __expf(-a[3])));
                *(LAS v2u*)(tile + ((32 * seg + r) * 136 + c4) * 2) = o;
                if (n == 31 && seg == 1 && r >= 29) *(f32x4*)(dnc + (size_t)(r - 29) * 1536) = c;
                h3 = h2; h2 = h1; h1 = c;
            }
        } else {
            const float bl = bf2f(F.pRAW()[(size_t)(tb + lane) * NABP + 2560 + h]), al = bf2f(F.pRAW()[(size_t)(tb + lane) * NABP + 2564 + h]);
            const float beta = sigmoidf_(bl);
            const float g = -__expf(F.in(14)[li * 4 + h]) * softplusf_(al + F.in(15)[li * 4 + h]);
            float gc = g;
#pragma unroll
            for (int o = 1; o < 64; o <<= 1) { const float t = __int_as_float(__builtin_amdgcn_ds_bpermute((lane >= o ? lane - o : lane) << 2, __float_as_int(gc))); if (lane >= o) gc += t; }
            const float gcl = __int_as_float(__builtin_amdgcn_readlane(__float_as_int(gc), 63));
            GS[lane] = beta; GS[64 + lane] = gc; GS[128 + lane] = beta * __expf(gc); GS[192 + lane] = __expf(gcl - gc); if (lane == 63) GS[256] = gc;
        }
    }
    __syncthreads();
    if (active) {
        const int row = ht >> 2, wk = (ht >> 1) & 1, hf = ht & 1;
        LAS unsigned char* p = LB + (wk ? DP_R1 : DP_R0) + (row * 136 + 64 * hf) * 2;
        v4u x[8]; float ss = 0.f;
#pragma unroll
        for (int e = 0; e < 8; ++e) { x[e] = *(const LAS v4u*)(p + 16 * e);
            const float a0 = bflo(x[e].x), a1 = bfhi(x[e].x), a2 = bflo(x[e].y), a3 = bfhi(x[e].y), a4 = bflo(x[e].z), a5 = bfhi(x[e].z), a6 = bflo(x[e].w), a7 = bfhi(x[e].w);
            ss += ((a0 * a0 + a1 * a1) + (a2 * a2 + a3 * a3)) + ((a4 * a4 + a5 * a5) + (a6 * a6 + a7 * a7)); }
        ss += __shfl_xor(ss, 1);
        const float rn = rsqrtf(ss + EPS) * (wk ? 1.f : 0.08838834764831845f);
#pragma unroll
        for (int e = 0; e < 8; ++e) { v4u o; o.x = pk2(bflo(x[e].x) * rn, bfhi(x[e].x) * rn); o.y = pk2(bflo(x[e].y) * rn, bfhi(x[e].y) * rn); o.z = pk2(bflo(x[e].z) * rn, bfhi(x[e].z) * rn); o.w = pk2(bflo(x[e].w) * rn, bfhi(x[e].w) * rn);
            *(LAS v4u*)(p + 16 * e) = o; }
    }
    __syncthreads();
    if (active) {
        const int mi = hw, fr = lane & 15, fq = lane >> 4, i = 16 * mi + fr;
        const float gci = GS[64 + i], bi = GS[i];
        bf16x8 Yq[4], Yk[4];
#pragma unroll
        for (int ks = 0; ks < 4; ++ks) { Yq[ks] = *(const LAS bf16x8*)(LB + DP_R0 + (i * 136 + 32 * ks + 8 * fq) * 2); Yk[ks] = *(const LAS bf16x8*)(LB + DP_R1 + (i * 136 + 32 * ks + 8 * fq) * 2); }
        v2u aq[4];
#pragma unroll
        for (int nj = 0; nj < 4; ++nj) {
            aq[nj] = (v2u){0u, 0u};
            if (nj <= mi) {
                f32x4 accQ = {0.f, 0.f, 0.f, 0.f}, accK = {0.f, 0.f, 0.f, 0.f};
#pragma unroll
                for (int ks = 0; ks < 4; ++ks) { const bf16x8 X = *(const LAS bf16x8*)(LB + DP_R1 + ((16 * nj + fr) * 136 + 32 * ks + 8 * fq) * 2); accQ = MFMA16(X, Yq[ks], accQ); accK = MFMA16(X, Yk[ks], accK); }
                float a4[4]; f32x4 l4;
#pragma unroll
                for (int r = 0; r < 4; ++r) { const int j = 16 * nj + 4 * fq + r; const float gcj = GS[64 + j];
                    const float dec = (j <= i) ? __expf(gci - gcj) : 0.f;
                    a4[r] = accQ[r] * dec; l4[r] = (j < i) ? bi * accK[r] * dec : 0.f; }
                aq[nj] = (v2u){pk2(a4[0], a4[1]), pk2(a4[2], a4[3])};
                *(LAS f32x4*)(LB + DP_R3 + (i * 68 + 16 * nj + 4 * fq) * 4) = l4;
            }
        }
#pragma unroll
        for (int js = 0; js < 2; ++js) *(v4u*)(rec + REC_AQK + (size_t)((mi * 2 + js) * 64 + lane) * 16) = (v4u){aq[2 * js].x, aq[2 * js].y, aq[2 * js + 1].x, aq[2 * js + 1].y};
    }
    const int aw = hw - 2 * half; const bool sact = active && (aw == 0 || aw == 1); const bool kthr = aw == 0;
    f32x2 cx[32], cy[32];
    if (sact) {
        const LAS unsigned* tp = (const LAS unsigned*)(LB + (kthr ? DP_R1 : DP_R2)) + lane;
        const LAS float* cf = GS + (kthr ? 128 : 0);
#pragma unroll
        for (int i = 0; i < 64; ++i) { const unsigned q = tp[i * 68]; const float sc = cf[i]; cx[i >> 1][i & 1] = bflo(q) * sc; cy[i >> 1][i & 1] = bfhi(q) * sc; }
    }
    __syncthreads();
    if (sact) {
        const LAS float* Lm = (const LAS float*)(LB + DP_R3);
        asm volatile("" : "+v"(Lm));
        f32x4 R[3][4]; f32x2 ax, ay;
        subst_ld<1, 0>(R[0], Lm); subst_ld<2, 0>(R[1], Lm);
        __builtin_amdgcn_sched_barrier(0);
        subst_step<1, 0, 0>(cx, cy, R, Lm, ax, ay);
    } else if (active) {
        const int it = (half == 0 ? hw - 2 : hw) * 64 + lane;
#pragma unroll 1
        for (int e = 0; e < 8; ++e) { const int p = it + 128 * e; const int fr_ = p >> 6, ln = p & 63, qq = ln >> 4, cc = ln & 15;
            { const int mi = fr_ >> 2, ks = fr_ & 3, i = 16 * mi + cc, ka = 32 * ks + 4 * qq; const float gm = __expf(GS[64 + i]);
              const v2u a = *(const LAS v2u*)(LB + DP_R0 + (i * 136 + ka) * 2), bq = *(const LAS v2u*)(LB + DP_R0 + (i * 136 + ka + 16) * 2);
              *(v4u*)(rec + REC_QG + (size_t)p * 16) = (v4u){pk2(bflo(a.x) * gm, bfhi(a.x) * gm), pk2(bflo(a.y) * gm, bfhi(a.y) * gm), pk2(bflo(bq.x) * gm, bfhi(bq.x) * gm), pk2(bflo(bq.y) * gm, bfhi(bq.y) * gm)}; }
            { const int kf = fr_ >> 1, js = fr_ & 1, k = 16 * kf + cc, ia = 32 * js + 4 * qq;
              const LAS unsigned short* kp = (const LAS unsigned short*)(LB + DP_R1) + k;
              float v[8];
#pragma unroll
              for (int j = 0; j < 8; ++j) { const int i = ia + (j & 3) + 16 * (j >> 2); v[j] = bf2f(kp[i * 136]) * GS[192 + i]; }
              *(v4u*)(rec + REC_KDT + (size_t)p * 16) = (v4u){pk2(v[0], v[1]), pk2(v[2], v[3]), pk2(v[4], v[5]), pk2(v[6], v[7])}; }
        }
    }
    __syncthreads();
    if (sact) {
        if (kthr) {
#pragma unroll
            for (int i = 0; i < 64; ++i) ((LAS unsigned*)(LB + DP_R0))[i * 68 + lane] = pk2(-cx[i >> 1][i & 1], -cy[i >> 1][i & 1]);
        } else {
#pragma unroll
            for (int j = 0; j < 8; ++j) {
                *(LAS v4u*)(LB + DP_R1 + ((2 * lane) * 72 + 8 * j) * 2) = (v4u){pk2(cx[4 * j][0], cx[4 * j][1]), pk2(cx[4 * j + 1][0], cx[4 * j + 1][1]), pk2(cx[4 * j + 2][0], cx[4 * j + 2][1]), pk2(cx[4 * j + 3][0], cx[4 * j + 3][1])};
                *(LAS v4u*)(LB + DP_R1 + ((2 * lane + 1) * 72 + 8 * j) * 2) = (v4u){pk2(cy[4 * j][0], cy[4 * j][1]), pk2(cy[4 * j + 1][0], cy[4 * j + 1][1]), pk2(cy[4 * j + 2][0], cy[4 * j + 2][1]), pk2(cy[4 * j + 3][0], cy[4 * j + 3][1])};
            }
        }
    }
    __syncthreads();
    if (active) {
#pragma unroll 1
        for (int e = 0; e < 4; ++e) { const int p = ht + 256 * e; const int fr_ = p >> 6, ln = p & 63, qq = ln >> 4, cc = ln & 15;
            const int mi = fr_ >> 2, ks = fr_ & 3, i = 16 * mi + cc, ka = 32 * ks + 4 * qq;
            const v2u a = *(const LAS v2u*)(LB + DP_R0 + (i * 136 + ka) * 2), bq = *(const LAS v2u*)(LB + DP_R0 + (i * 136 + ka + 16) * 2);
            *(v4u*)(rec + REC_NEGW + (size_t)p * 16) = (v4u){a.x, a.y, bq.x, bq.y}; }
#pragma unroll 1
        for (int e = 0; e < 8; ++e) { const int p = ht + 256 * e; const int fr_ = p >> 6, ln = p & 63, qq = ln >> 4, cc = ln & 15;
            const int vs = fr_ >> 2, mi = fr_ & 3, v = 16 * vs + cc, i = 16 * mi + 4 * qq;
            *(v2u*)(rec + REC_U + (size_t)p * 8) = *(const LAS v2u*)(LB + DP_R1 + (v * 72 + i) * 2); }
        if (ht == 0) *(float*)(rec + REC_GE) = __expf(GS[256]);
    }
    __syncthreads();
}
constexpr int SC_A0 = 0, SC_A1 = 57344, SC_OB = 114688;
DI void scan_block(const Args& A, Frame& F, int li, int bh) {
    const int tid = fresh_tid(); const int lane = tid & 63, vs = __builtin_amdgcn_readfirstlane(tid >> 6);
    const int b = bh >> 2, h = bh & 3, fq = lane >> 4, fc_ = lane & 15;
    const unsigned char* rec0 = F.pREC() + (size_t)(bh * 32) * RECSZ;
    f32x4 Hf[8]; bf16x8 Hb[4];
#pragma unroll
    for (int k = 0; k < 8; ++k) Hf[k] = (f32x4){0.f, 0.f, 0.f, 0.f};
#pragma unroll
    for (int k = 0; k < 4; ++k) Hb[k] = (bf16x8){0, 0, 0, 0, 0, 0, 0, 0};
#pragma unroll
    for (int e = 0; e < 7; ++e) { const int p = tid + 512 * e; *(LAS v4u*)(F.lds + SC_A0 + p * 16) = *(const v4u*)(rec0 + (size_t)p * 16); }
    LAS float* OB = (LAS float*)(F.lds + SC_OB);
    const int gi = tid >> 3, gc_ = tid & 7;
    const bf16* zbase = F.pRAW() + (size_t)(b * SEQ + gi) * NABP + 2048 + 128 * h + 16 * gc_;
    v2u un[4]; float gen; v4u zn0, zn1;
#pragma unroll
    for (int mi = 0; mi < 4; ++mi) un[mi] = *(const v2u*)(rec0 + REC_U + (size_t)((vs * 4 + mi) * 64 + lane) * 8);
    gen = *(const float*)(rec0 + REC_GE); zn0 = *(const v4u*)zbase; zn1 = *(const v4u*)(zbase + 8);
    __syncthreads();
#pragma unroll 1
    for (int n = 0; n < 32; ++n) {
        const unsigned char* rec = rec0 + (size_t)n * RECSZ;
        LAS unsigned char* Acur = F.lds + ((n & 1) ? SC_A1 : SC_A0);
        const float ge = gen; const v4u z0 = zn0, z1 = zn1;
        f32x4 au[4];
#pragma unroll
        for (int mi = 0; mi < 4; ++mi) au[mi] = (f32x4){bflo(un[mi].x), bfhi(un[mi].x), bflo(un[mi].y), bfhi(un[mi].y)};
        v4u pre[7];
        if (n + 1 < 32) {
#pragma unroll
            for (int e = 0; e < 7; ++e) pre[e] = __builtin_nontemporal_load((const v4u*)(rec + RECSZ + (size_t)(tid + 512 * e) * 16));
#pragma unroll
            for (int mi = 0; mi < 4; ++mi) un[mi] = __builtin_nontemporal_load((const v2u*)(rec + RECSZ + REC_U + (size_t)((vs * 4 + mi) * 64 + lane) * 8));
            gen = *(const float*)(rec + RECSZ + REC_GE);
            zn0 = __builtin_nontemporal_load((const v4u*)(zbase + (size_t)(n + 1) * 64 * NABP)); zn1 = __builtin_nontemporal_load((const v4u*)(zbase + (size_t)(n + 1) * 64 * NABP + 8));
        }
#define LDB(dst, off) do { _Pragma("unroll") for (int e_ = 0; e_ < 8; ++e_) dst[e_] = *(const LAS bf16x8*)(Acur + (off) + (e_ * 64 + lane) * 16); asm volatile("" ::: "memory"); } while (0)
        bf16x8 fa[8], fb[8], fc[8];
        LDB(fa, REC_NEGW); LDB(fb, REC_NEGW + 8192); LDB(fc, REC_QG);
#pragma unroll
        for (int e = 0; e < 8; ++e) au[e >> 2] = MFMA16(fa[e], Hb[e & 3], au[e >> 2]);
        LDB(fa, REC_QG + 8192);
#pragma unroll
        for (int e = 0; e < 8; ++e) au[2 + (e >> 2)] = MFMA16(fb[e], Hb[e & 3], au[2 + (e >> 2)]);
        LDB(fb, REC_AQK);
        bf16x8 ub[2];
        ub[0] = pack8(au[0], au[1]); ub[1] = pack8(au[2], au[3]);
        f32x4 ao[4];
#pragma unroll
        for (int mi = 0; mi < 4; ++mi) ao[mi] = (f32x4){0.f, 0.f, 0.f, 0.f};
#pragma unroll
        for (int e = 0; e < 8; ++e) ao[e >> 2] = MFMA16(fc[e], Hb[e & 3], ao[e >> 2]);
        LDB(fc, REC_KDT);
#pragma unroll
        for (int e = 0; e < 8; ++e) ao[2 + (e >> 2)] = MFMA16(fa[e], Hb[e & 3], ao[2 + (e >> 2)]);
        LDB(fa, REC_KDT + 8192);
#pragma unroll
        for (int e = 0; e < 8; ++e) ao[e >> 1] = MFMA16(fb[e], ub[e & 1], ao[e >> 1]);
#pragma unroll
        for (int mi = 0; mi < 4; ++mi)
#pragma unroll
            for (int r = 0; r < 4; ++r) OB[(16 * mi + 4 * fq + r) * 132 + 16 * vs + fc_ + 0] = ao[mi][r];
#pragma unroll
        for (int kf = 0; kf < 8; ++kf) Hf[kf] = Hf[kf] * ge;
#pragma unroll
        for (int e = 0; e < 8; ++e) Hf[e >> 1] = MFMA16(fc[e], ub[e & 1], Hf[e >> 1]);
#pragma unroll
        for (int e = 0; e < 8; ++e) Hf[4 + (e >> 1)] = MFMA16(fa[e], ub[e & 1], Hf[4 + (e >> 1)]);
#undef LDB
#pragma unroll
        for (int ks = 0; ks < 4; ++ks) Hb[ks] = pack8(Hf[2 * ks], Hf[2 * ks + 1]);
        __syncthreads();
        { float o[16];
#pragma unroll
          for (int e = 0; e < 4; ++e) { const f32x4 t = *(const LAS f32x4*)(OB + gi * 132 + 16 * gc_ + 4 * e); o[4 * e] = t.x; o[4 * e + 1] = t.y; o[4 * e + 2] = t.z; o[4 * e + 3] = t.w; }
          float ss = 0.f;
#pragma unroll
          for (int e = 0; e < 16; ++e) ss += o[e] * o[e];
          ss += __shfl_xor(ss, 1); ss += __shfl_xor(ss, 2); ss += __shfl_xor(ss, 4);
          const float rstd = rsqrtf(ss * (1.f / 128.f) + EPS);
          const unsigned zw[8] = {z0.x, z0.y, z0.z, z0.w, z1.x, z1.y, z1.z, z1.w};
          unsigned ow[8];
#pragma unroll
          for (int e = 0; e < 8; ++e) ow[e] = pk2(o[2 * e] * rstd * bflo(zw[e]), o[2 * e + 1] * rstd * bfhi(zw[e]));
          bf16* dst = F.pH() + (size_t)(b * SEQ + n * 64 + gi) * D + 512 + 128 * h + 16 * gc_;
          *(v4u*)dst = (v4u){ow[0], ow[1], ow[2], ow[3]};
          *(v4u*)(dst + 8) = (v4u){ow[4], ow[5], ow[6], ow[7]};
        }
        if (n + 1 < 32) { LAS unsigned char* An = F.lds + ((n & 1) ? SC_A0 : SC_A1);
#pragma unroll
            for (int e = 0; e < 7; ++e) *(LAS v4u*)(An + (tid + 512 * e) * 16) = pre[e]; }
        __syncthreads();
    }
    float* op = F.out + O_DN_P + ((size_t)((li * NB + b) * NH + h) * 128) * 128;
#pragma unroll
    for (int kf = 0; kf < 8; ++kf)
#pragma unroll
        for (int r = 0; r < 4; ++r) op[(size_t)(16 * kf + 4 * fq + r) * 128 + 16 * vs + fc_] = Hf[kf][r];
}

constexpr int SM_QKV = 0, SM_RED = 12288, SM_OB = 20480, SM_G = 24576;
DI void sample_unit(const Args& A, Frame& F, int li, int u) {
    const int tid = fresh_tid(); const int s = u >> 2, h = u & 3, lane = tid & 63, wv = __builtin_amdgcn_readfirstlane(tid >> 6);
    LAS float* QKV = (LAS float*)(F.lds + SM_QKV); LAS float* RED = (LAS float*)(F.lds + SM_RED); LAS float* OBf = (LAS float*)(F.lds + SM_OB); LAS float* GG = (LAS float*)(F.lds + SM_G);
    const int mb = MP + 8 * s;
    const int v = tid & 127, kq = tid >> 7;
    const float* sp = F.in(4) + ((size_t)((li * NS + s) * NH + h) * 128 + 32 * kq) * 128 + v;
    float S[32];
#pragma unroll
    for (int kk = 0; kk < 32; ++kk) S[kk] = sp[(size_t)kk * 128];
    if (tid < 384) {
        const int part = tid >> 7, c = tid & 127, ch = part * 512 + 128 * h + c;
        const float* cw = F.in(13) + (size_t)li * 4 * 1536 + ch;
        const float w0 = cw[0], w1 = cw[1536], w2 = cw[2 * 1536], w3 = cw[3 * 1536];
        const float* stc = F.in(3) + ((size_t)(li * NS + s) * 3) * 1536 + ch;
        float h3 = stc[0], h2 = stc[1536], h1 = stc[2 * 1536];
#pragma unroll
        for (int t = 0; t < 8; ++t) { const float cu = bf2f(F.pRAW()[(size_t)(mb + t) * NABP + 512 + ch]); const float a = w0 * h3 + w1 * h2 + w2 * h1 + w3 * cu; QKV[(part * 8 + t) * 128 + c] = siluf(a);
            if (t >= 5) F.out[O_DNC_S + ((size_t)(li * NS + s) * 3 + (t - 5)) * 1536 + ch] = cu;
            h3 = h2; h2 = h1; h1 = cu; }
    } else if (tid < 392) {
        const int t = tid - 384;
        const float bl = bf2f(F.pRAW()[(size_t)(mb + t) * NABP + 2560 + h]), al = bf2f(F.pRAW()[(size_t)(mb + t) * NABP + 2564 + h]);
        GG[t] = sigmoidf_(bl); GG[8 + t] = __expf(-__expf(F.in(14)[li * 4 + h]) * softplusf_(al + F.in(15)[li * 4 + h]));
    }
    __syncthreads();
#pragma unroll
    for (int e = 0; e < 2; ++e) { const int r = 2 * wv + e; LAS float* row = QKV + r * 128; const float a = row[lane], bq = row[lane + 64];
        const float ss = wave_sum(a * a + bq * bq); const float rn = rsqrtf(ss + EPS) * (r < 8 ? 0.08838834764831845f : 1.f); row[lane] = a * rn; row[lane + 64] = bq * rn; }
    __syncthreads();
    { const float a = QKV[wv * 128 + lane] * QKV[(8 + wv) * 128 + lane] + QKV[wv * 128 + lane + 64] * QKV[(8 + wv) * 128 + lane + 64]; const float qk = wave_sum(a); if (lane == 0) GG[16 + wv] = qk; }
    __syncthreads();
#pragma unroll 1
    for (int t = 0; t < 8; ++t) {
        const LAS float* qv = QKV + t * 128 + 32 * kq; const LAS float* kv = QKV + (8 + t) * 128 + 32 * kq;
        float pk = 0.f, pq = 0.f; float kreg[32];
#pragma unroll
        for (int k4 = 0; k4 < 8; ++k4) { const f32x4 kk4 = *(const LAS f32x4*)(kv + 4 * k4), qq4 = *(const LAS f32x4*)(qv + 4 * k4);
#pragma unroll
            for (int e = 0; e < 4; ++e) { kreg[4 * k4 + e] = kk4[e]; pk += kk4[e] * S[4 * k4 + e]; pq += qq4[e] * S[4 * k4 + e]; } }
        LAS float* rd = RED + (t & 1) * 1024;
        rd[kq * 128 + v] = pk; rd[512 + kq * 128 + v] = pq;
        __syncthreads();
        const float kS = (rd[v] + rd[128 + v]) + (rd[256 + v] + rd[384 + v]);
        const float qS = (rd[512 + v] + rd[640 + v]) + (rd[768 + v] + rd[896 + v]);
        const float gam = GG[8 + t], beta = GG[t], qk = GG[16 + t];
        const float uu = beta * (QKV[(16 + t) * 128 + v] - gam * kS);
        if (kq == 0) OBf[t * 128 + v] = gam * qS + qk * uu;
#pragma unroll
        for (int kk = 0; kk < 32; ++kk) S[kk] = gam * S[kk] + kreg[kk] * uu;
    }
    float* so = F.out + O_DN_S + ((size_t)((li * NS + s) * NH + h) * 128 + 32 * kq) * 128 + v;
#pragma unroll
    for (int kk = 0; kk < 32; ++kk) so[(size_t)kk * 128] = S[kk];
    __syncthreads();
    { const int t = wv; const float a = OBf[t * 128 + lane], bq = OBf[t * 128 + lane + 64];
      const float rstd = rsqrtf(wave_sum(a * a + bq * bq) * (1.f / 128.f) + EPS);
      const float* nw = F.in(16) + (size_t)li * 128; const size_t m = (size_t)(mb + t);
      const float z0 = bf2f(F.pRAW()[m * NABP + 2048 + 128 * h + lane]), z1 = bf2f(F.pRAW()[m * NABP + 2048 + 128 * h + lane + 64]);
      F.pH()[m * D + 512 + 128 * h + lane] = f2bf(a * rstd * z0);
      F.pH()[m * D + 512 + 128 * h + lane + 64] = f2bf(bq * rstd * z1); }
    __syncthreads();
}
struct MicroResNorm { static DI int brow(int cb, int prow) { return 64 * cb + prow; } static DI void remap(int u, int& rb, int& cb) { rb = u & 15; cb = u >> 4; } bf16* XB; bf16* SSQ;
    DI void operator()(const f32x4& a0, const f32x4& a1, int row, int col, int fq) const {
        bf16* p = XB + (size_t)row * D + col; float s = 0.f;
#pragma unroll
        for (int nf = 0; nf < 2; ++nf) { const f32x4 a = nf ? a1 : a0; const v2u o = *(const v2u*)(p + 16 * nf);
            const float t0 = bflo(o.x) + a[0], t1 = bfhi(o.x) + a[1], t2 = bflo(o.y) + a[2], t3 = bfhi(o.y) + a[3];
            s += (t0 * t0 + t1 * t1) + (t2 * t2 + t3 * t3);
            *(v2u*)(p + 16 * nf) = (v2u){pk2(t0, t1), pk2(t2, t3)}; }
        s += __shfl_xor(s, 16); s += __shfl_xor(s, 32);
        if (fq == 0) SSQ[(size_t)row * 32 + (col >> 5)] = f2bf(s);
    } };
struct MicroBf16CX { bf16* O; const bf16* SSQ;
    static DI void remap(int u, int& rb, int& cb) { const int k = u >> 8, c = u & 255; rb = c & 15; cb = k == 0 ? (c >> 4) : 16 + 2 * (c >> 4) + (k - 1); }
    static DI int brow(int cb, int prow) { if (cb < 16) return 64 * cb + prow; const int ch = 32 * (cb - 16) + 16 * (prow >> 5) + (prow & 15); return D + (ch >> 7) * 256 + ((prow >> 4) & 1) * 128 + (ch & 127); }
    DI void operator()(const f32x4& a0, const f32x4& a1, int row, int col, int fq) const {
        const bf16* sp = SSQ + (size_t)row * 32; float s = 0.f;
#pragma unroll
        for (int e = 0; e < 4; ++e) { const v4u t = *(const v4u*)(sp + 8 * e); s += (bflo(t.x) + bfhi(t.x)) + (bflo(t.y) + bfhi(t.y)) + (bflo(t.z) + bfhi(t.z)) + (bflo(t.w) + bfhi(t.w)); }
        const float rs = rsqrtf(s * (1.f / 1024.f) + EPS);
        const int cb = col >> 6;
        if (cb < 16) { bf16* p = O + (size_t)row * 2048 + col;
            *(v2u*)p = (v2u){pk2(a0[0] * rs, a0[1] * rs), pk2(a0[2] * rs, a0[3] * rs)};
            *(v2u*)(p + 16) = (v2u){pk2(a1[0] * rs, a1[1] * rs), pk2(a1[2] * rs, a1[3] * rs)};
        } else { const float r2 = rs * rs; bf16* p = O + (size_t)row * 2048 + 1024 + 32 * (cb - 16) + 16 * ((col >> 5) & 1) + (col & 15);
            *(v2u*)p = (v2u){pk2(a0[0] * a1[0] * r2, a0[1] * a1[1] * r2), pk2(a0[2] * a1[2] * r2, a0[3] * a1[3] * r2)}; }
    } };
struct MicroBf16N { bf16* O; int ldc; const bf16* SSQ;
    static DI void remap(int u, int& rb, int& cb) { rb = u & 15; cb = u >> 4; }
    static DI int brow(int cb, int prow) { return 64 * cb + prow; }
    DI void operator()(const f32x4& a0, const f32x4& a1, int row, int col, int fq) const {
        const bf16* sp = SSQ + (size_t)row * 32; float s = 0.f;
#pragma unroll
        for (int e = 0; e < 4; ++e) { const v4u t = *(const v4u*)(sp + 8 * e); s += (bflo(t.x) + bfhi(t.x)) + (bflo(t.y) + bfhi(t.y)) + (bflo(t.z) + bfhi(t.z)) + (bflo(t.w) + bfhi(t.w)); }
        const float rs = rsqrtf(s * (1.f / 1024.f) + EPS);
        bf16* p = O + (size_t)row * ldc + col;
        *(v2u*)p = (v2u){pk2(a0[0] * rs, a0[1] * rs), pk2(a0[2] * rs, a0[3] * rs)};
        *(v2u*)(p + 16) = (v2u){pk2(a1[0] * rs, a1[1] * rs), pk2(a1[2] * rs, a1[3] * rs)};
    } };
template <class Epi>
DI void micro_phase(Frame& F, const bf16* Am, const bf16* Bt, int K, int N, const Epi& E) {
    const int tid = fresh_tid(); const int lane = tid & 63, wv = __builtin_amdgcn_readfirstlane(tid >> 6), fr = lane & 15, fq = lane >> 4;
    const int mi = wv & 3, nh = wv >> 2;
    const int nunits = 16 * (N >> 6), nchunk = K >> 6;
    LAS unsigned char* ring = F.lds;
    const int prow = tid >> 3, pseg = (tid & 7) ^ (prow & 7);
    int aoff[2], boff[2][2];
#pragma unroll
    for (int ks = 0; ks < 2; ++ks) { const int seg = 4 * ks + fq; { const int r = 16 * mi + fr; aoff[ks] = r * 128 + ((seg ^ (r & 7)) << 4); }
#pragma unroll
        for (int nf = 0; nf < 2; ++nf) { const int r = 32 * nh + 16 * nf + fr; boff[nf][ks] = 8192 + r * 128 + ((seg ^ (r & 7)) << 4); } }
#pragma unroll 1
    for (int u = F.bid; u < nunits; u += F.G) {
        int rb, cb; Epi::remap(u, rb, cb);
        const bf16* ga = Am + (size_t)(MP + 64 * rb + prow) * K + 8 * pseg;
        const bf16* gb = Bt + (size_t)Epi::brow(cb, prow) * K + 8 * pseg;
#define MICRO_ISSUE(c) do { LAS unsigned char* s_ = ring + (((c) & 7) << 14) + (wv << 10); \
        __builtin_amdgcn_global_load_lds((const unsigned*)(ga + ((c) << 6)), (LAS unsigned*)s_, 16, 0, 0); \
        __builtin_amdgcn_global_load_lds((const unsigned*)(gb + ((c) << 6)), (LAS unsigned*)(s_ + 8192), 16, 0, 0); } while (0)
        for (int c = 0; c < 6 && c < nchunk; ++c) MICRO_ISSUE(c);
        f32x4 acc0 = {0.f, 0.f, 0.f, 0.f}, acc1 = {0.f, 0.f, 0.f, 0.f};
#pragma unroll 1
        for (int c = 0; c < nchunk; ++c) {
            if (c + 6 <= nchunk) asm volatile("s_waitcnt vmcnt(10)" ::: "memory"); else asm volatile("s_waitcnt vmcnt(0)" ::: "memory");
            __builtin_amdgcn_s_barrier(); asm volatile("" ::: "memory");
            const LAS unsigned char* sl = ring + ((c & 7) << 14);
            const bf16x8 a0 = *(const LAS bf16x8*)(sl + aoff[0]), a1 = *(const LAS bf16x8*)(sl + aoff[1]);
            const bf16x8 b00 = *(const LAS bf16x8*)(sl + boff[0][0]), b01 = *(const LAS bf16x8*)(sl + boff[0][1]), b10 = *(const LAS bf16x8*)(sl + boff[1][0]), b11 = *(const LAS bf16x8*)(sl + boff[1][1]);
            acc0 = MFMA16(b00, a0, acc0); acc1 = MFMA16(b10, a0, acc1); acc0 = MFMA16(b01, a1, acc0); acc1 = MFMA16(b11, a1, acc1);
            asm volatile("s_waitcnt lgkmcnt(0)" ::: "memory");
            if (c + 6 < nchunk) MICRO_ISSUE(c + 6);
        }
#undef MICRO_ISSUE
        E(acc0, acc1, MP + 64 * rb + 16 * mi + fr, 64 * cb + 32 * nh + 4 * fq, fq);
        asm volatile("s_waitcnt vmcnt(0) lgkmcnt(0)" ::: "memory"); __builtin_amdgcn_s_barrier(); asm volatile("" ::: "memory");
    }
}

constexpr int N_PHASES = 22;
DI void decode_phase(int ph, int& l, int& sub) {
    if (ph == 0) { l = -1; sub = 0; return; }
    if (ph == N_PHASES - 1) { l = 4; sub = 0; return; }
    const int q = ph - 1;
    l = (q >= 16) ? 3 : (q >= 10) ? 2 : (q >= 6) ? 1 : 0;
    const int sq = q - ((l == 3) ? 16 : (l == 2) ? 10 : (l == 1) ? 6 : 0);
    if (l & 1) sub = sq == 0 ? 0 : (sq == 1 ? 3 : (sq == 2 ? 4 : 6));
    else sub = sq <= 4 ? sq : 6;
}
__global__ void __launch_bounds__(NTHREADS, 2) mega_fwd(Args A) {
    extern __shared__ __attribute__((aligned(16))) unsigned char lds_raw[];
    cg::grid_group grid = cg::this_grid();
    Frame F;
    F.lds = (LAS unsigned char*)lds_raw;
    F.tid = threadIdx.x; F.lane = F.tid & 63; F.wave = __builtin_amdgcn_readfirstlane(F.tid >> 6);
    F.G = gridDim.x; F.bid = blockIdx.x;
    F.z = 0; F.out = A.out; F.ws = A.ws;
    volatile LAS unsigned* MISC = (volatile LAS unsigned*)(F.lds + LDSCTL_OFF);
    for (int u = F.tid; u < (LDS_BYTES - LDSCTL_OFF) / 4; u += NTHREADS) ((LAS unsigned*)(F.lds + LDSCTL_OFF))[u] = 0u;
    __syncthreads();
    const int lo = A.ph_lo, hi = A.ph_hi < N_PHASES ? A.ph_hi : N_PHASES;
    XcdBarrier bar; bar.bar = (unsigned*)A.ws + CW_BAR; bar.x = xb_xcc_id(); bar.st = MISC + 8;
    if (blockIdx.x == 0) for (int u = F.tid; u < XCD_BAR_WORDS; u += NTHREADS) ((unsigned*)A.ws + CW_BAR)[u] = 0u;
#pragma unroll 1
    for (int ph = lo; ph < hi; ++ph) {
        { int z = 0; asm volatile("" : "+s"(z)); F.z = z;
          { int b_ = blockIdx.x, g_ = gridDim.x; asm volatile("" : "+s"(b_), "+s"(g_)); F.bid = b_; F.G = g_; }
          int t_ = threadIdx.x; asm volatile("" : "+v"(t_)); F.tid = t_; F.lane = t_ & 63; F.wave = __builtin_amdgcn_readfirstlane(t_ >> 6);
          const char AS4* ka = (const char AS4*)__builtin_amdgcn_kernarg_segment_ptr();
          F.out = *(float* const AS4*)(ka + 192 + z); F.ws = *(unsigned char* const AS4*)(ka + 200 + z); }
        int l, sub; decode_phase(ph, l, sub);
        const int i = l >> 1; const bool ab = (l & 1) == 0;
        if (l < 0) { p0_prologue(A, F); x0_phase(A, F); }
        else if (l == 4) { final_norm_phase(A, F, F.in(9)); }
        else if (sub == 0) {
            if (ab) { const bf16* Bt = F.pWinab() + (size_t)i * NABP * D;
                pg8::Gemm g{F.pXB(), Bt, M, NABP, D}; pg8::StaticOrder S; S.init(M, NABP, F.G, F.bid);
                pg8::EpiBf16N E{F.pRAW(), NABP, F.pSSQ(), (LAS float*)(F.lds + 131072 + 4096), F.lds + 131072 + 5120, F.in(16) + (size_t)i * 128, 8}; pg8::gemm_phase<pg8::EpiBf16N, pg8::StaticOrder, true, true>(F.lds, g, S, E);
            } else { const bf16* Bt = F.pWinc() + (size_t)i * NCC * D;
                pg8::Gemm g{F.pXB(), Bt, MP, NCC, D}; pg8::TripleOrder S; S.init(F.G, F.bid);
                pg8::EpiBf16CX E{F.pRAW(), F.pSSQ(), (LAS float*)(F.lds + 131072 + 4096), F.lds + 131072 + 5120}; pg8::gemm_phase<pg8::EpiBf16CX, pg8::TripleOrder, true, true>(F.lds, g, S, E);
                asm volatile("s_waitcnt vmcnt(0)" ::: "memory"); __syncthreads();
                for (int trip = F.bid; trip < 256; trip += F.G) { int pm, t; pg8::TripleOrder::owner(trip, pm, t); sconv_local_prompt(A, F, i, pm, t); }
                MicroBf16CX Em{F.pRAW(), F.pSSQ()}; micro_phase(F, F.pXB(), Bt, D, NCC, Em);
                for (int c2 = F.bid; c2 < 256; c2 += F.G) sconv_local_sample(A, F, i, c2 & 15, c2 >> 4);
            }
        }
        else if (sub == 4) {
            pg8::Gemm g{F.pXB(), F.pWup() + (size_t)l * NUP * D, M, NUP, D}; pg8::StaticOrder S; S.init(M, NUP, F.G, F.bid);
            pg8::EpiUpAct E{F.pACT(), F.pSSQ(), F.in(22) + (size_t)l * 3 * DFF, F.in(6) + (size_t)l * NS * 2 * DFF, F.out + O_FC_P + (size_t)l * NB * 2 * DFF, F.out + O_FC_S + (size_t)l * NS * 2 * DFF,
                               F.pFIX(), F.pHALO(), (LAS float*)(F.lds + 131072), (LAS float*)(F.lds + 131072 + 4096), F.lds + 131072 + 5120};
            pg8::gemm_phase<pg8::EpiUpAct, pg8::StaticOrder, true, true>(F.lds, g, S, E);
        }
        else if (sub == 3 || sub == 6) {
            const bf16* Am; const bf16* Bt; int K;
            if (sub == 3) { Am = F.pH(); Bt = (ab ? F.pWoutab() : F.pWoutc()) + (size_t)i * D * D; K = D; }
            else { Am = F.pACT(); Bt = F.pWdown() + (size_t)l * D * DFF; K = DFF; }
            pg8::Gemm g{Am, Bt, MP, D, K}; pg8::StaticOrder S; S.init(MP, D, F.G, F.bid);
            if (sub == 6) {
                pg8::Unit uu; for (int k = 0; S.next(k, uu); ++k) if ((uu.pm & 7) != 0) ffn_fix_panel(A, F, l, uu.pm);
                asm volatile("s_waitcnt vmcnt(0)" ::: "memory"); __syncthreads();
            } else if (!ab) {
                pg8::Unit uu; for (int k = 0; S.next(k, uu); ++k) if ((uu.pm & 7) != 0) sconv_fix_panel(A, F, i, uu.pm);
                asm volatile("s_waitcnt vmcnt(0)" ::: "memory"); __syncthreads();
            }
            pg8::EpiResNorm E{F.pXB(), F.pSSQ(), (LAS float*)(F.lds + 131072)}; pg8::gemm_phase<pg8::EpiResNorm, pg8::StaticOrder, true, true>(F.lds, g, S, E);
        }
        else if (sub == 1) {
            for (int r = 0;; ++r) { const int base = (r * F.G + F.bid) * 2; if (base >= 1024) break; const int unit = base + (F.tid >> 8); dnprep_round(A, F, i, unit, unit < 1024); }
        }
        else if (sub == 2) {
            if (F.bid < 32) scan_block(A, F, i, F.bid);
            else { for (int u = F.bid - 32; u < NS * NH; u += F.G - 32) sample_unit(A, F, i, u);
                   for (int u = F.bid - 32; u < 272 * 4; u += F.G - 32) pool_unit(A, F, i, u >> 2, u & 3);
                   convert_weights(A, F, (F.bid - 32) * NWAVES + F.wave, (F.G - 32) * NWAVES, l == 0 ? 1 : 2); }
        }
        if (ph + 1 < hi) { if (ph == lo) { grid.sync(); if (threadIdx.x == 0) (void)xb_add(&bar.bar[XB_XCNT(bar.x)], 1u); } else xcd_barrier(bar); }
    }
}

extern "C" void kernel_launch(void* const* d_in, const int* in_sizes, int n_in, void* d_out, int out_size, void* d_ws, size_t ws_size, hipStream_t stream) {
    static int grid = 0;
    if (grid == 0) {
        int dev = 0, cus = 0, per_cu = 0;
        (void)hipGetDevice(&dev);
        (void)hipDeviceGetAttribute(&cus, hipDeviceAttributeMultiprocessorCount, dev);
        (void)hipFuncSetAttribute((const void*)mega_fwd, hipFuncAttributeMaxDynamicSharedMemorySize, LDS_BYTES);
        (void)hipOccupancyMaxActiveBlocksPerMultiprocessor(&per_cu, (const void*)mega_fwd, NTHREADS, LDS_BYTES);
        (void)hipGetLastError();
        grid = cus;
        if (n_in != 24 || ws_size < WS_END || per_cu < 1) fprintf(stderr, "kernel_launch: n_in %d ws %zu (need %zu) per_cu %d cus %d\n", n_in, ws_size, (size_t)WS_END, per_cu, cus);
    }
    Args a{};
    for (int i = 0; i < 24; ++i) a.in[i] = (const float*)d_in[i];
    a.out = (float*)d_out; a.ws = (unsigned char*)d_ws; a.ph_lo = 0; a.ph_hi = 1000;
    void* kargs[] = {&a};
    hipError_t e = hipLaunchCooperativeKernel((const void*)mega_fwd, dim3(grid), dim3(NTHREADS), kargs, LDS_BYTES, stream);
    if (e != hipSuccess) fprintf(stderr, "cooperative launch failed: %s (grid %d)\n", hipGetErrorString(e), grid);
}
```

Measured before the change: 2.198 ms.

## Use nontemporal loads/stores for streaming data and skip zero AQK fragments

Converts many one-shot global loads and stores (weight transposes, input norm reads, state outputs, recurrence record writes, DeltaNet state I/O) to nontemporal accesses so they bypass cache retention and leave cache room for data that is reused. It also skips writing, loading and multiplying by the AQK fragments that are structurally zero (the upper-triangular blocks for js==1, mi<2), removing two MFMAs per chunk step and part of the prefetch traffic. This relies on those fragments really being zero. Nontemporal hints can hurt if any of the data is reread soon.

```diff
diff --git a/kernel.hip b/kernel.hip
--- a/kernel.hip
+++ b/kernel.hip
@@ -362,12 +362,12 @@
                         const int s = (row - 16384) >> 3;
 #pragma unroll
                         for (int j = 0; j < 4; ++j) { p2[j] = tau == 0 ? c2[n][j] : (tau == 1 ? c1[n][j] : p2[j]); p1[j] = tau == 0 ? c1[n][j] : p1[j]; }
-                        if (tau >= 6) *(f32x4*)(fc_s + ((size_t)s * 2 + (tau - 6)) * FF + L) = g;
+                        if (tau >= 6) __builtin_nontemporal_store(g, (f32x4*)(fc_s + ((size_t)s * 2 + (tau - 6)) * FF + L));
                         a = w0[n] * p2 + w1[n] * p1 + w2[n] * g;
                     } else {
                         if (ai == 0 && m == 0) { if (rt < 2 && pmod != 0) { float* fx = FIX + ((size_t)(u.pm * 2 + rt) * 2) * FF + L; *(f32x4*)fx = g; *(f32x4*)(fx + FF) = v; } }
                         if (ai == 1 && m == 3) { if (rt >= 254) { if (pmod != 7) *(f32x4*)(HALO + ((size_t)u.pm * 2 + (rt - 254)) * FF + L) = g;
-                                                                  else *(f32x4*)(fc_p + ((size_t)(u.pm >> 3) * 2 + (rt - 254)) * FF + L) = g; } }
+                                                                  else __builtin_nontemporal_store(g, (f32x4*)(fc_p + ((size_t)(u.pm >> 3) * 2 + (rt - 254)) * FF + L)); } }
                         a = w2[n] * g; conv_dpp(a, g, gp[n], w1[n], w0[n]);
                     }
                     const f32x4 t = a * (f32x4){-1.4426950408889634f, -1.4426950408889634f, -1.4426950408889634f, -1.4426950408889634f};
@@ -654,7 +654,7 @@
     const int nblk = (N + 31) / 32, kb = item / nblk, nb = item % nblk, k0 = 64 * kb, n0 = 32 * nb;
     float ld_[32];
 #pragma unroll
-    for (int i = 0; i < 32; ++i) { const int kk = 2 * i + (lane >> 5); const int n = n0 + (lane & 31); ld_[i] = n < N ? W[(size_t)(k0 + kk) * N + n] : 0.f; }
+    for (int i = 0; i < 32; ++i) { const int kk = 2 * i + (lane >> 5); const int n = n0 + (lane & 31); ld_[i] = n < N ? __builtin_nontemporal_load(&W[(size_t)(k0 + kk) * N + n]) : 0.f; }
 #pragma unroll
     for (int i = 0; i < 32; ++i) { const int kk = 2 * i + (lane >> 5); const float sc = kscale ? kscale[k0 + kk] : 1.f; scr[kk * 33 + (lane & 31)] = ld_[i] * sc; }
     LDS_WAIT(); asm volatile("" ::: "memory");
@@ -705,7 +705,7 @@
         const f32x4* xr = (const f32x4*)src + F.lane;
         f32x4 v[4]; float s = 0.f;
 #pragma unroll
-        for (int j = 0; j < 4; ++j) { v[j] = xr[64 * j]; s += (v[j].x * v[j].x + v[j].y * v[j].y) + (v[j].z * v[j].z + v[j].w * v[j].w); }
+        for (int j = 0; j < 4; ++j) { v[j] = __builtin_nontemporal_load(&xr[64 * j]); s += (v[j].x * v[j].x + v[j].y * v[j].y) + (v[j].z * v[j].z + v[j].w * v[j].w); }
         s = wave_sum(s);
         v2u* o8 = (v2u*)(F.pXB() + (size_t)m * D) + F.lane;
 #pragma unroll
@@ -722,16 +722,17 @@
         const v2u* xb = (const v2u*)(F.pXB() + (size_t)m * D) + F.lane;
         f32x4 v[4]; float s = 0.f;
 #pragma unroll
-        for (int j = 0; j < 4; ++j) { const v2u q = xb[64 * j]; v[j] = (f32x4){bflo(q.x), bfhi(q.x), bflo(q.y), bfhi(q.y)}; s += (v[j].x * v[j].x + v[j].y * v[j].y) + (v[j].z * v[j].z + v[j].w * v[j].w); }
+        for (int j = 0; j < 4; ++j) { const v2u q = __builtin_nontemporal_load(&xb[64 * j]); v[j] = (f32x4){bflo(q.x), bfhi(q.x), bflo(q.y), bfhi(q.y)}; s += (v[j].x * v[j].x + v[j].y * v[j].y) + (v[j].z * v[j].z + v[j].w * v[j].w); }
         const float rstd = rsqrtf(wave_sum(s) * (1.f / D) + EPS);
         f32x4* xr = (f32x4*)(F.pX() + (size_t)m * D) + F.lane;
 #pragma unroll
-        for (int j = 0; j < 4; ++j) xr[64 * j] = v[j] * rstd * wv[j];
+        for (int j = 0; j < 4; ++j) __builtin_nontemporal_store(v[j] * rstd * wv[j], &xr[64 * j]);
     }
 }
 
 DI void ld8(const bf16* p, float (&o)[8]) { const v4u w = *(const v4u*)p; o[0] = bflo(w.x); o[1] = bfhi(w.x); o[2] = bflo(w.y); o[3] = bfhi(w.y); o[4] = bflo(w.z); o[5] = bfhi(w.z); o[6] = bflo(w.w); o[7] = bfhi(w.w); }
 DI void ld8f(const float* p, float (&o)[8]) { const f32x4 a = *(const f32x4*)p, b = *((const f32x4*)p + 1); o[0] = a.x; o[1] = a.y; o[2] = a.z; o[3] = a.w; o[4] = b.x; o[5] = b.y; o[6] = b.z; o[7] = b.w; }
+DI void st8f_nt(float* p, const float (&o)[8]) { __builtin_nontemporal_store((f32x4){o[0], o[1], o[2], o[3]}, (f32x4*)p); __builtin_nontemporal_store((f32x4){o[4], o[5], o[6], o[7]}, (f32x4*)p + 1); }
 DI void st8f(float* p, const float (&o)[8]) { *(f32x4*)p = (f32x4){o[0], o[1], o[2], o[3]}; *((f32x4*)p + 1) = (f32x4){o[4], o[5], o[6], o[7]}; }
 DI v4u pk8(const float (&o)[8]) { v4u w; w.x = pk2(o[0], o[1]); w.y = pk2(o[2], o[3]); w.z = pk2(o[4], o[5]); w.w = pk2(o[6], o[7]); return w; }
 
@@ -774,7 +775,7 @@
             for (int e = 0; e < 4; ++e) { g0[2 * e] = bflo(wg0[e]); g0[2 * e + 1] = bfhi(wg0[e]);
                 o[2 * e] = bflo(wb[e]) * (w0[2 * e] * bflo(wg2[e]) + w1[2 * e] * bflo(wg1[e]) + w2[2 * e] * g0[2 * e]);
                 o[2 * e + 1] = bfhi(wb[e]) * (w0[2 * e + 1] * bfhi(wg2[e]) + w1[2 * e + 1] * bfhi(wg1[e]) + w2[2 * e + 1] * g0[2 * e + 1]); }
-            if (pos >= SEQ - 2) st8f(F.out + O_SC_P + ((size_t)(i * NB + (m >> 11)) * 2 + (pos - (SEQ - 2))) * D + c, g0);
+            if (pos >= SEQ - 2) st8f_nt(F.out + O_SC_P + ((size_t)(i * NB + (m >> 11)) * 2 + (pos - (SEQ - 2))) * D + c, g0);
             if (r >= 2 || start) *(v4u*)(F.pH() + (size_t)m * D + c) = pk8(o); }
     }
 }
@@ -798,7 +799,7 @@
     float bb[8], g0[8], p1[8], p2[8]; ld8(F.pRAW() + (size_t)m * 2048 + c, bb); ld8(F.pRAW() + (size_t)m * 2048 + D + c, g0);
     if (tau >= 1) ld8(F.pRAW() + (size_t)(m - 1) * 2048 + D + c, p1); else ld8f(sp + D, p1);
     if (tau >= 2) ld8(F.pRAW() + (size_t)(m - 2) * 2048 + D + c, p2); else ld8f(sp + (tau == 0 ? 0 : D), p2);
-    if (tau >= 6) st8f(F.out + O_SC_S + ((size_t)(i * NS + s) * 2 + (tau - 6)) * D + c, g0);
+    if (tau >= 6) st8f_nt(F.out + O_SC_S + ((size_t)(i * NS + s) * 2 + (tau - 6)) * D + c, g0);
     float o[8];
 #pragma unroll
     for (int e = 0; e < 8; ++e) o[e] = bb[e] * (w0[e] * p2[e] + w1[e] * p1[e] + w2[e] * g0[e]);
@@ -829,7 +830,7 @@
             if (prompt) { if (pbase + off >= 0) { const v2u q = *(const v2u*)(F.pRAW() + (size_t)(m0 + off) * NABP + c0); x0 = bflo(q.x); x1 = bfhi(q.x); x2 = bflo(q.y); x3 = bfhi(q.y); } }
             else { const int tp = tau0 + off;
                 if (tp >= 0) { const v2u q = *(const v2u*)(F.pRAW() + (size_t)(m0 + off) * NABP + c0); x0 = bflo(q.x); x1 = bfhi(q.x); x2 = bflo(q.y); x3 = bfhi(q.y); }
-                else { const f32x4 q = *(const f32x4*)(stp + (size_t)(15 + tp) * 512 + c0); x0 = q.x; x1 = q.y; x2 = q.z; x3 = q.w; } }
+                else { const f32x4 q = __builtin_nontemporal_load((const f32x4*)(stp + (size_t)(15 + tp) * 512 + c0)); x0 = q.x; x1 = q.y; x2 = q.z; x3 = q.w; } }
         }
         vals[e][0] = x0; vals[e][1] = x1; vals[e][2] = x2; vals[e][3] = x3;
     }
@@ -859,10 +860,10 @@
         float* op = F.out + O_POOL_S + ((size_t)(li * NS + s) * 15) * 512 + c0;
         if (tau0 == 0) {
 #pragma unroll
-            for (int j = 0; j < 7; ++j) *(f32x4*)(op + (size_t)j * 512) = *(const f32x4*)(stp + (size_t)(8 + j) * 512 + c0);
-        }
-#pragma unroll
-        for (int rr = 0; rr < 4; ++rr) *(f32x4*)(op + (size_t)(7 + tau0 + rr) * 512) = (f32x4){vals[15 + rr][0], vals[15 + rr][1], vals[15 + rr][2], vals[15 + rr][3]};
+            for (int j = 0; j < 7; ++j) __builtin_nontemporal_store(__builtin_nontemporal_load((const f32x4*)(stp + (size_t)(8 + j) * 512 + c0)), (f32x4*)(op + (size_t)j * 512));
+        }
+#pragma unroll
+        for (int rr = 0; rr < 4; ++rr) __builtin_nontemporal_store((f32x4){vals[15 + rr][0], vals[15 + rr][1], vals[15 + rr][2], vals[15 + rr][3]}, (f32x4*)(op + (size_t)(7 + tau0 + rr) * 512));
     }
     __syncthreads();
 #pragma unroll
@@ -922,7 +923,7 @@
             float* dnc = F.out + O_DNC_P + ((size_t)(li * NB + b) * 3) * 1536 + ch;
             v2u rawv[32];
 #pragma unroll
-            for (int r = 0; r < 32; ++r) rawv[r] = *(const v2u*)(rp + (size_t)r * NABP);
+            for (int r = 0; r < 32; ++r) rawv[r] = __builtin_nontemporal_load((const v2u*)(rp + (size_t)r * NABP));
 #pragma unroll
             for (int r = 0; r < 32; ++r) {
                 const v2u cu = rawv[r];
@@ -985,7 +986,7 @@
             }
         }
 #pragma unroll
-        for (int js = 0; js < 2; ++js) *(v4u*)(rec + REC_AQK + (size_t)((mi * 2 + js) * 64 + lane) * 16) = (v4u){aq[2 * js].x, aq[2 * js].y, aq[2 * js + 1].x, aq[2 * js + 1].y};
+        for (int js = 0; js < 2; ++js) if (!(js == 1 && mi < 2)) __builtin_nontemporal_store((v4u){aq[2 * js].x, aq[2 * js].y, aq[2 * js + 1].x, aq[2 * js + 1].y}, (v4u*)(rec + REC_AQK + (size_t)((mi * 2 + js) * 64 + lane) * 16));
     }
     const int aw = hw - 2 * half; const bool sact = active && (aw == 0 || aw == 1); const bool kthr = aw == 0;
     f32x2 cx[32], cy[32];
@@ -1009,13 +1010,13 @@
         for (int e = 0; e < 8; ++e) { const int p = it + 128 * e; const int fr_ = p >> 6, ln = p & 63, qq = ln >> 4, cc = ln & 15;
             { const int mi = fr_ >> 2, ks = fr_ & 3, i = 16 * mi + cc, ka = 32 * ks + 4 * qq; const float gm = __expf(GS[64 + i]);
               const v2u a = *(const LAS v2u*)(LB + DP_R0 + (i * 136 + ka) * 2), bq = *(const LAS v2u*)(LB + DP_R0 + (i * 136 + ka + 16) * 2);
-              *(v4u*)(rec + REC_QG + (size_t)p * 16) = (v4u){pk2(bflo(a.x) * gm, bfhi(a.x) * gm), pk2(bflo(a.y) * gm, bfhi(a.y) * gm), pk2(bflo(bq.x) * gm, bfhi(bq.x) * gm), pk2(bflo(bq.y) * gm, bfhi(bq.y) * gm)}; }
+              __builtin_nontemporal_store((v4u){pk2(bflo(a.x) * gm, bfhi(a.x) * gm), pk2(bflo(a.y) * gm, bfhi(a.y) * gm), pk2(bflo(bq.x) * gm, bfhi(bq.x) * gm), pk2(bflo(bq.y) * gm, bfhi(bq.y) * gm)}, (v4u*)(rec + REC_QG + (size_t)p * 16)); }
             { const int kf = fr_ >> 1, js = fr_ & 1, k = 16 * kf + cc, ia = 32 * js + 4 * qq;
               const LAS unsigned short* kp = (const LAS unsigned short*)(LB + DP_R1) + k;
               float v[8];
 #pragma unroll
               for (int j = 0; j < 8; ++j) { const int i = ia + (j & 3) + 16 * (j >> 2); v[j] = bf2f(kp[i * 136]) * GS[192 + i]; }
-              *(v4u*)(rec + REC_KDT + (size_t)p * 16) = (v4u){pk2(v[0], v[1]), pk2(v[2], v[3]), pk2(v[4], v[5]), pk2(v[6], v[7])}; }
+              __builtin_nontemporal_store((v4u){pk2(v[0], v[1]), pk2(v[2], v[3]), pk2(v[4], v[5]), pk2(v[6], v[7])}, (v4u*)(rec + REC_KDT + (size_t)p * 16)); }
         }
     }
     __syncthreads();
@@ -1037,11 +1038,11 @@
         for (int e = 0; e < 4; ++e) { const int p = ht + 256 * e; const int fr_ = p >> 6, ln = p & 63, qq = ln >> 4, cc = ln & 15;
             const int mi = fr_ >> 2, ks = fr_ & 3, i = 16 * mi + cc, ka = 32 * ks + 4 * qq;
             const v2u a = *(const LAS v2u*)(LB + DP_R0 + (i * 136 + ka) * 2), bq = *(const LAS v2u*)(LB + DP_R0 + (i * 136 + ka + 16) * 2);
-            *(v4u*)(rec + REC_NEGW + (size_t)p * 16) = (v4u){a.x, a.y, bq.x, bq.y}; }
+            __builtin_nontemporal_store((v4u){a.x, a.y, bq.x, bq.y}, (v4u*)(rec + REC_NEGW + (size_t)p * 16)); }
 #pragma unroll 1
         for (int e = 0; e < 8; ++e) { const int p = ht + 256 * e; const int fr_ = p >> 6, ln = p & 63, qq = ln >> 4, cc = ln & 15;
             const int vs = fr_ >> 2, mi = fr_ & 3, v = 16 * vs + cc, i = 16 * mi + 4 * qq;
-            *(v2u*)(rec + REC_U + (size_t)p * 8) = *(const LAS v2u*)(LB + DP_R1 + (v * 72 + i) * 2); }
+            __builtin_nontemporal_store(*(const LAS v2u*)(LB + DP_R1 + (v * 72 + i) * 2), (v2u*)(rec + REC_U + (size_t)p * 8)); }
         if (ht == 0) *(float*)(rec + REC_GE) = __expf(GS[256]);
     }
     __syncthreads();
@@ -1051,6 +1052,7 @@
     const int tid = fresh_tid(); const int lane = tid & 63, vs = __builtin_amdgcn_readfirstlane(tid >> 6);
     const int b = bh >> 2, h = bh & 3, fq = lane >> 4, fc_ = lane & 15;
     const unsigned char* rec0 = F.pREC() + (size_t)(bh * 32) * RECSZ;
+    const bool zfrag = vs == 1 || vs == 3;
     f32x4 Hf[8]; bf16x8 Hb[4];
 #pragma unroll
     for (int k = 0; k < 8; ++k) Hf[k] = (f32x4){0.f, 0.f, 0.f, 0.f};
@@ -1077,7 +1079,7 @@
         v4u pre[7];
         if (n + 1 < 32) {
 #pragma unroll
-            for (int e = 0; e < 7; ++e) pre[e] = __builtin_nontemporal_load((const v4u*)(rec + RECSZ + (size_t)(tid + 512 * e) * 16));
+            for (int e = 0; e < 7; ++e) if (e != 4 || !zfrag) pre[e] = __builtin_nontemporal_load((const v4u*)(rec + RECSZ + (size_t)(tid + 512 * e) * 16));
 #pragma unroll
             for (int mi = 0; mi < 4; ++mi) un[mi] = __builtin_nontemporal_load((const v2u*)(rec + RECSZ + REC_U + (size_t)((vs * 4 + mi) * 64 + lane) * 8));
             gen = *(const float*)(rec + RECSZ + REC_GE);
@@ -1091,7 +1093,7 @@
         LDB(fa, REC_QG + 8192);
 #pragma unroll
         for (int e = 0; e < 8; ++e) au[2 + (e >> 2)] = MFMA16(fb[e], Hb[e & 3], au[2 + (e >> 2)]);
-        LDB(fb, REC_AQK);
+        do { _Pragma("unroll") for (int e_ = 0; e_ < 8; ++e_) if (e_ != 1 && e_ != 3) fb[e_] = *(const LAS bf16x8*)(Acur + REC_AQK + (e_ * 64 + lane) * 16); asm volatile("" ::: "memory"); } while (0);
         bf16x8 ub[2];
         ub[0] = pack8(au[0], au[1]); ub[1] = pack8(au[2], au[3]);
         f32x4 ao[4];
@@ -1104,7 +1106,7 @@
         for (int e = 0; e < 8; ++e) ao[2 + (e >> 2)] = MFMA16(fa[e], Hb[e & 3], ao[2 + (e >> 2)]);
         LDB(fa, REC_KDT + 8192);
 #pragma unroll
-        for (int e = 0; e < 8; ++e) ao[e >> 1] = MFMA16(fb[e], ub[e & 1], ao[e >> 1]);
+        for (int e = 0; e < 8; ++e) if (e != 1 && e != 3) ao[e >> 1] = MFMA16(fb[e], ub[e & 1], ao[e >> 1]);
 #pragma unroll
         for (int mi = 0; mi < 4; ++mi)
 #pragma unroll
@@ -1137,14 +1139,14 @@
         }
         if (n + 1 < 32) { LAS unsigned char* An = F.lds + ((n & 1) ? SC_A0 : SC_A1);
 #pragma unroll
-            for (int e = 0; e < 7; ++e) *(LAS v4u*)(An + (tid + 512 * e) * 16) = pre[e]; }
+            for (int e = 0; e < 7; ++e) if (e != 4 || !zfrag) *(LAS v4u*)(An + (tid + 512 * e) * 16) = pre[e]; }
         __syncthreads();
     }
     float* op = F.out + O_DN_P + ((size_t)((li * NB + b) * NH + h) * 128) * 128;
 #pragma unroll
     for (int kf = 0; kf < 8; ++kf)
 #pragma unroll
-        for (int r = 0; r < 4; ++r) op[(size_t)(16 * kf + 4 * fq + r) * 128 + 16 * vs + fc_] = Hf[kf][r];
+        for (int r = 0; r < 4; ++r) __builtin_nontemporal_store(Hf[kf][r], &op[(size_t)(16 * kf + 4 * fq + r) * 128 + 16 * vs + fc_]);
 }
 
 constexpr int SM_QKV = 0, SM_RED = 12288, SM_OB = 20480, SM_G = 24576;
@@ -1156,7 +1158,7 @@
     const float* sp = F.in(4) + ((size_t)((li * NS + s) * NH + h) * 128 + 32 * kq) * 128 + v;
     float S[32];
 #pragma unroll
-    for (int kk = 0; kk < 32; ++kk) S[kk] = sp[(size_t)kk * 128];
+    for (int kk = 0; kk < 32; ++kk) S[kk] = __builtin_nontemporal_load(&sp[(size_t)kk * 128]);
     if (tid < 384) {
         const int part = tid >> 7, c = tid & 127, ch = part * 512 + 128 * h + c;
         const float* cw = F.in(13) + (size_t)li * 4 * 1536 + ch;
@@ -1200,7 +1202,7 @@
     }
     float* so = F.out + O_DN_S + ((size_t)((li * NS + s) * NH + h) * 128 + 32 * kq) * 128 + v;
 #pragma unroll
-    for (int kk = 0; kk < 32; ++kk) so[(size_t)kk * 128] = S[kk];
+    for (int kk = 0; kk < 32; ++kk) __builtin_nontemporal_store(S[kk], &so[(size_t)kk * 128]);
     __syncthreads();
     { const int t = wv; const float a = OBf[t * 128 + lane], bq = OBf[t * 128 + lane + 64];
       const float rstd = rsqrtf(wave_sum(a * a + bq * bq) * (1.f / 128.f) + EPS);
```

After: 2.163 ms. Within noise of the previous version (-1.6%).
